# Kernel tuning notes

Hardware: AMD Instinct MI355X
Metric: run time of the kernel (lower is better)

The kernel has to match this reference:

```python
"""One hybrid decoder layer (Hymba-style parallel head groups) over all SEQ positions.

Mixing sub-layer: adaLN-modulated pre-RMSNorm -> ONE combined input projection whose columns
are partitioned between a MoBA head group (8 heads) and an NSA head group (8 query heads, 2 KV
groups, three branches with their own K/V) -> per-head outputs concatenated -> ONE output projection
-> adaLN gate -> residual. Channel sub-layer: adaLN-modulated pre-RMSNorm -> SwiGLU FFN -> gate -> residual.
T5 relative-position bias (one table shared across layers) on all softmax logits except NSA's
compressed branch (which carries its own learned intra-block position embedding). QK-norm everywhere.

Inputs: x (BATCH, SEQ, D_MODEL), c (BATCH, D_MODEL), parameters stacked over DEPTH.
Output: (BATCH, SEQ, D_MODEL).
"""
import math
import jax, jax.numpy as jnp
from jax import lax
import numpy as np

D_MODEL = 1024
BATCH = 4
SEQ = 8192
DEPTH = 1

HEAD_DIM = 64
N_HEADS = D_MODEL // HEAD_DIM
H_A = N_HEADS // 2
H_B = N_HEADS - H_A
G_B = 2
R_B = H_B // G_B
BLK_A = 256
TOPK_A = 3
QC_A = 32
CMP_LEN = 32
CMP_STRIDE = 16
CMP_HIDDEN = 256
SEL_BLK = 64
SEL_TOPK = 16
WINDOW = 512
QC_B = 64
N_BUCKETS = 32
MAX_DIST = 128
FFN_HIDDEN = ((8 * D_MODEL // 3 + 255) // 256) * 256
ADA_CHUNKS = 6
PAD_MULT = 256
W_IN_COLS = 3 * H_A * HEAD_DIM + H_B * HEAD_DIM + 6 * G_B * HEAD_DIM + 3 * H_B
NEG = -1e30
BIG = 1e9
EPS = 1e-6


def rmsnorm(x, g):
    xf = x.astype(jnp.float32)
    y = xf * lax.rsqrt(jnp.mean(xf * xf, axis=-1, keepdims=True) + EPS)
    return (y * g.astype(jnp.float32)).astype(x.dtype)


def t5_bucket(dist):
    max_exact = N_BUCKETS // 2
    d = jnp.maximum(dist, 0)
    df = jnp.maximum(d, 1).astype(jnp.float32)
    large = max_exact + (jnp.log(df / max_exact) / math.log(MAX_DIST / max_exact)
                         * (N_BUCKETS - max_exact)).astype(jnp.int32)
    large = jnp.minimum(large, N_BUCKETS - 1)
    return jnp.where(d < max_exact, d, large)


def masked_softmax(logits, mask):
    z = jnp.where(mask, logits.astype(jnp.float32), NEG)
    p = jax.nn.softmax(z, axis=-1)
    return jnp.where(mask, p, 0.0)


def moba_attention(q, k, v, tab):
    B, H, Sp, D = q.shape
    nb = Sp // BLK_A
    n_sel = max(1, min(TOPK_A, nb - 1))
    scale = D ** -0.5
    kb = k.reshape(B, H, nb, BLK_A, D)
    vb = v.reshape(B, H, nb, BLK_A, D)
    kmean = jnp.mean(kb.astype(jnp.float32), axis=3)
    bi = jnp.arange(B)[:, None, None, None]
    hi = jnp.arange(H)[None, :, None, None]
    blk_ids = jnp.arange(nb)
    offs = jnp.arange(BLK_A)
    n_chunks = Sp // QC_A
    q_chunks = q.reshape(B, H, n_chunks, QC_A, D).transpose(2, 0, 1, 3, 4)

    def chunk(args):
        ci, qc = args
        pos_q = ci * QC_A + jnp.arange(QC_A)
        own = (ci * QC_A) // BLK_A
        s = jnp.einsum('bhqd,bhnd->bhqn', qc.astype(jnp.float32), kmean)
        s = jnp.where(blk_ids < own, s, -jnp.inf)
        top_s, top_i = lax.top_k(s, n_sel)
        sel_ok = jnp.isfinite(top_s)
        kg = kb[bi, hi, top_i]
        vg = vb[bi, hi, top_i]
        key_pos = top_i[..., None] * BLK_A + offs
        l_sel = jnp.einsum('bhqd,bhqnkd->bhqnk', qc, kg).astype(jnp.float32) * scale
        l_sel = l_sel + tab[hi[..., None], t5_bucket(pos_q[:, None, None] - key_pos)]
        l_sel = l_sel.reshape(B, H, QC_A, n_sel * BLK_A)
        m_sel = jnp.broadcast_to(sel_ok[..., None], (B, H, QC_A, n_sel, BLK_A)).reshape(B, H, QC_A, n_sel * BLK_A)
        k_own = lax.dynamic_slice_in_dim(k, own * BLK_A, BLK_A, axis=2)
        v_own = lax.dynamic_slice_in_dim(v, own * BLK_A, BLK_A, axis=2)
        own_pos = own * BLK_A + offs
        l_own = jnp.einsum('bhqd,bhkd->bhqk', qc, k_own).astype(jnp.float32) * scale
        l_own = l_own + tab[:, t5_bucket(pos_q[:, None] - own_pos[None, :])]
        m_own = jnp.broadcast_to(own_pos[None, :] <= pos_q[:, None], l_own.shape)
        p = masked_softmax(jnp.concatenate([l_sel, l_own], axis=-1),
                           jnp.concatenate([m_sel, m_own], axis=-1)).astype(v.dtype)
        p_sel, p_own = p[..., :n_sel * BLK_A], p[..., n_sel * BLK_A:]
        return (jnp.einsum('bhqk,bhqkd->bhqd', p_sel, vg.reshape(B, H, QC_A, n_sel * BLK_A, D))
                + jnp.einsum('bhqk,bhkd->bhqd', p_own, v_own))

    out = lax.map(chunk, (jnp.arange(n_chunks), q_chunks))
    return out.transpose(1, 0, 3, 2, 4).reshape(B, Sp, H * D)


def compress(kv, pe, w1, w2):
    B, G, Sp, D = kv.shape
    n_cmp = (Sp - CMP_LEN) // CMP_STRIDE + 1
    idx = jnp.arange(n_cmp)[:, None] * CMP_STRIDE + jnp.arange(CMP_LEN)[None, :]
    blocks = kv[:, :, idx] + pe
    hid = jax.nn.gelu(blocks.reshape(B, G, n_cmp, CMP_LEN * D) @ w1)
    return hid @ w2


def nsa_attention(q, k_cmp, v_cmp, k_sel, v_sel, k_win, v_win, gates, tab):
    B, G, R, Sp, D = q.shape
    scale = D ** -0.5
    n_cmp = k_cmp.shape[2]
    nb = Sp // SEL_BLK
    n_sel = min(SEL_TOPK, nb)
    cmp_end = jnp.arange(n_cmp) * CMP_STRIDE + CMP_LEN - 1
    cs = jnp.arange(n_cmp)[:, None] * CMP_STRIDE
    ss = jnp.arange(nb)[None, :] * SEL_BLK
    overlap = ((cs < ss + SEL_BLK) & (cs + CMP_LEN > ss)).astype(jnp.float32)
    ksb = k_sel.reshape(B, G, nb, SEL_BLK, D)
    vsb = v_sel.reshape(B, G, nb, SEL_BLK, D)
    k_win_p = jnp.pad(k_win, ((0, 0), (0, 0), (WINDOW, 0), (0, 0)))
    v_win_p = jnp.pad(v_win, ((0, 0), (0, 0), (WINDOW, 0), (0, 0)))
    bi = jnp.arange(B)[:, None, None, None]
    gi = jnp.arange(G)[None, :, None, None]
    hb = jnp.arange(H_B).reshape(1, G, R, 1, 1)
    blk_ids = jnp.arange(nb)
    offs = jnp.arange(SEL_BLK)
    win_offs = jnp.arange(WINDOW + QC_B)
    n_chunks = Sp // QC_B
    q_chunks = q.reshape(B, G, R, n_chunks, QC_B, D).transpose(3, 0, 1, 2, 4, 5)
    g_chunks = gates.reshape(B, G, R, n_chunks, QC_B, 3).transpose(3, 0, 1, 2, 4, 5)

    def chunk(args):
        ci, qc, gc = args
        pos_q = ci * QC_B + jnp.arange(QC_B)
        l_c = jnp.einsum('bgrqd,bgnd->bgrqn', qc, k_cmp).astype(jnp.float32) * scale
        p_c = masked_softmax(l_c, cmp_end[None, :] <= pos_q[:, None])
        o_c = jnp.einsum('bgrqn,bgnd->bgrqd', p_c.astype(v_cmp.dtype), v_cmp)
        imp = jnp.einsum('bgrqn,nj->bgqj', p_c, overlap)
        cur = pos_q // SEL_BLK
        ok = blk_ids[None, :] <= cur[:, None]
        forced = (blk_ids[None, :] == 0) | (blk_ids[None, :] == cur[:, None]) | (blk_ids[None, :] == cur[:, None] - 1)
        score = jnp.where(ok, jnp.where(forced, BIG, imp), -jnp.inf)
        top_s, top_i = lax.top_k(score, n_sel)
        sel_ok = jnp.isfinite(top_s)
        kg = ksb[bi, gi, top_i]
        vg = vsb[bi, gi, top_i]
        n_keys = n_sel * SEL_BLK
        key_pos = (top_i[..., None] * SEL_BLK + offs).reshape(B, G, QC_B, n_keys)
        l_s = jnp.einsum('bgrqd,bgqnkd->bgrqnk', qc, kg).reshape(B, G, R, QC_B, n_keys).astype(jnp.float32) * scale
        l_s = l_s + tab[hb, t5_bucket(pos_q[:, None] - key_pos)[:, :, None]]
        m_s = ((key_pos <= pos_q[:, None]) & jnp.repeat(sel_ok, SEL_BLK, axis=-1))[:, :, None]
        p_s = masked_softmax(l_s, m_s).astype(v_sel.dtype)
        o_s = jnp.einsum('bgrqk,bgqkd->bgrqd', p_s, vg.reshape(B, G, QC_B, n_keys, D))
        kw = lax.dynamic_slice_in_dim(k_win_p, ci * QC_B, WINDOW + QC_B, axis=2)
        vw = lax.dynamic_slice_in_dim(v_win_p, ci * QC_B, WINDOW + QC_B, axis=2)
        w_pos = ci * QC_B - WINDOW + win_offs
        dist = pos_q[:, None] - w_pos[None, :]
        m_w = (dist >= 0) & (dist < WINDOW) & (w_pos[None, :] >= 0)
        l_w = jnp.einsum('bgrqd,bgkd->bgrqk', qc, kw).astype(jnp.float32) * scale
        l_w = l_w + tab[:, t5_bucket(dist)].reshape(G, R, QC_B, WINDOW + QC_B)
        p_w = masked_softmax(l_w, m_w).astype(v_win.dtype)
        o_w = jnp.einsum('bgrqk,bgkd->bgrqd', p_w, vw)
        return gc[..., 0:1] * o_c + gc[..., 1:2] * o_s + gc[..., 2:3] * o_w

    out = lax.map(chunk, (jnp.arange(n_chunks), q_chunks, g_chunks))
    return out.transpose(1, 0, 4, 2, 3, 5).reshape(B, Sp, G * R * D)


def setup_inputs(seed: int = 0) -> dict:
    key = jax.random.key(seed)
    ks = jax.random.split(key, 24)
    L, D, DH = DEPTH, D_MODEL, HEAD_DIM

    def nrm(k, shape, s):
        return jax.random.normal(k, shape, jnp.float32) * s

    def gain(k, shape):
        return 1.0 + 0.05 * jax.random.normal(k, shape, jnp.float32)

    return {
        'x': nrm(ks[0], (BATCH, SEQ, D), 1.0),
        'c': nrm(ks[1], (BATCH, D), 1.0),
        'rel_bias': nrm(ks[2], (N_BUCKETS, N_HEADS), 0.5),
        'w_ada': nrm(ks[3], (L, D, ADA_CHUNKS * D), 0.5 * D ** -0.5),
        'b_ada': nrm(ks[4], (L, ADA_CHUNKS * D), 0.01),
        'g_mix': gain(ks[5], (L, D)),
        'w_in': nrm(ks[6], (L, D, W_IN_COLS), D ** -0.5),
        'q_norm_a': gain(ks[7], (L, DH)),
        'k_norm_a': gain(ks[8], (L, DH)),
        'q_norm_b': gain(ks[9], (L, DH)),
        'k_norm_cmp': gain(ks[10], (L, DH)),
        'k_norm_sel': gain(ks[11], (L, DH)),
        'k_norm_win': gain(ks[12], (L, DH)),
        'cmp_pe_k': nrm(ks[13], (L, CMP_LEN, DH), 0.5),
        'cmp_w1_k': nrm(ks[14], (L, CMP_LEN * DH, CMP_HIDDEN), (CMP_LEN * DH) ** -0.5),
        'cmp_w2_k': nrm(ks[15], (L, CMP_HIDDEN, DH), CMP_HIDDEN ** -0.5),
        'cmp_pe_v': nrm(ks[16], (L, CMP_LEN, DH), 0.5),
        'cmp_w1_v': nrm(ks[17], (L, CMP_LEN * DH, CMP_HIDDEN), (CMP_LEN * DH) ** -0.5),
        'cmp_w2_v': nrm(ks[18], (L, CMP_HIDDEN, DH), CMP_HIDDEN ** -0.5),
        'w_out': nrm(ks[19], (L, D, D), D ** -0.5),
        'g_ffn': gain(ks[20], (L, D)),
        'w_gu': nrm(ks[21], (L, D, 2 * FFN_HIDDEN), D ** -0.5),
        'w_down': nrm(ks[22], (L, FFN_HIDDEN, D), FFN_HIDDEN ** -0.5),
    }


def reference(x, c, rel_bias, w_ada, b_ada, g_mix, w_in, q_norm_a, k_norm_a, q_norm_b,
              k_norm_cmp, k_norm_sel, k_norm_win, cmp_pe_k, cmp_w1_k, cmp_w2_k,
              cmp_pe_v, cmp_w1_v, cmp_w2_v, w_out, g_ffn, w_gu, w_down):
    B, S, D = x.shape
    DH = HEAD_DIM
    Sp = -(-S // PAD_MULT) * PAD_MULT
    tab = rel_bias.T
    tab_a, tab_b = tab[:H_A], tab[H_A:]
    sizes = [H_A * DH] * 3 + [H_B * DH] + [G_B * DH] * 6 + [3 * H_B]
    split_at = [int(v) for v in np.cumsum(sizes)[:-1]]

    def heads_a(t):
        return t.reshape(B, Sp, H_A, DH).transpose(0, 2, 1, 3)

    def kv_heads(t):
        return t.reshape(B, Sp, G_B, DH).transpose(0, 2, 1, 3)

    for l in range(DEPTH):
        mod = jax.nn.silu(c) @ w_ada[l] + b_ada[l]
        sh_m, sc_m, gt_m, sh_f, sc_f, gt_f = jnp.split(mod, ADA_CHUNKS, axis=-1)
        h = rmsnorm(x, g_mix[l]) * (1.0 + sc_m[:, None]) + sh_m[:, None]
        h = jnp.pad(h, ((0, 0), (0, Sp - S), (0, 0)))
        proj = h @ w_in[l]
        qa, ka, va, qb, kc, vc, ksl, vsl, kwn, vwn, gl = jnp.split(proj, split_at, axis=-1)
        qa = rmsnorm(heads_a(qa), q_norm_a[l])
        ka = rmsnorm(heads_a(ka), k_norm_a[l])
        o_a = moba_attention(qa, ka, heads_a(va), tab_a)
        qb = rmsnorm(qb.reshape(B, Sp, G_B, R_B, DH).transpose(0, 2, 3, 1, 4), q_norm_b[l])
        k_cmp = rmsnorm(compress(kv_heads(kc), cmp_pe_k[l], cmp_w1_k[l], cmp_w2_k[l]), k_norm_cmp[l])
        v_cmp = compress(kv_heads(vc), cmp_pe_v[l], cmp_w1_v[l], cmp_w2_v[l])
        k_s = rmsnorm(kv_heads(ksl), k_norm_sel[l])
        k_w = rmsnorm(kv_heads(kwn), k_norm_win[l])
        gates = jax.nn.sigmoid(gl.reshape(B, Sp, G_B, R_B, 3).transpose(0, 2, 3, 1, 4))
        o_b = nsa_attention(qb, k_cmp, v_cmp, k_s, kv_heads(vsl), k_w, kv_heads(vwn), gates, tab_b)
        mix = jnp.concatenate([o_a, o_b], axis=-1)[:, :S]
        x = x + gt_m[:, None] * (mix @ w_out[l])
        h = rmsnorm(x, g_ffn[l]) * (1.0 + sc_f[:, None]) + sh_f[:, None]
        gate, up = jnp.split(h @ w_gu[l], 2, axis=-1)
        x = x + gt_f[:, None] * ((jax.nn.silu(gate) * up) @ w_down[l])
    return x
```

## Files before the change

kernel.hip:

```cpp
#include <hip/hip_runtime.h>
#include <hip/hip_cooperative_groups.h>
#include <cstdint>
#include <cstdio>
namespace cg = cooperative_groups;
#define HYBRID 0
namespace pg8 {
#define PG8_LAS __attribute__((address_space(3)))
typedef unsigned short bf16_t;
typedef short bf16x8 __attribute__((ext_vector_type(8)));
typedef float f32x4 __attribute__((ext_vector_type(4)));
typedef unsigned u32x4 __attribute__((ext_vector_type(4)));
constexpr int BM = 256, BK = 64, HALF = 128, HTB = HALF * BK * 2  , STAGE_BYTES = 8 * HTB, NXCD = 8, WGM = 8;

__host__ __device__ __forceinline__ int lds_byte(int r, int c) { const int st = (r >> 4) * 2 + (c >> 5), rr = r & 15, cc = c & 31, ob = rr * 64 + cc * 2; return st * 1024 + (ob ^ (((ob >> 9) & 1) << 5)); }
__host__ __device__ __forceinline__ void stage_rc(int b, int& R, int& C) { const int st = b / 1024, sb = b % 1024, swz = sb ^ (((sb >> 9) & 1) << 5); R = (st >> 1) * 16 + swz / 64; C = (st & 1) * 32 + (swz % 64) / 2; }
__host__ __device__ __forceinline__ int perm32(int rho) { const int n = rho >> 4, i = rho & 15; return 8 * (i >> 2) + 4 * n + (i & 3); }

struct Unit { int pm, pn; };
struct Gemm { const bf16_t* A; const bf16_t* Bt; int M, N, K; };

struct StaticOrder {
    int nM, nN, nwg, G, c;
    __host__ __device__ void init(int M, int N, int G_, int c_) { nM = M / BM; nN = N / BM; nwg = nM * nN; G = G_; c = c_; }
    __host__ __device__ bool next(int i, Unit& u) const {
        const long L = (long)i * G + c; if (L >= nwg) return false;
        int wgid = (int)L; { const int q = nwg / NXCD, r = nwg % NXCD, xcd = wgid % NXCD, off = wgid / NXCD; wgid = (xcd < r ? xcd * (q + 1) : r * (q + 1) + (xcd - r) * q) + off; }
        const int nig = WGM * nN, gid = wgid / nig, fm = gid * WGM, gsz = (nM - fm) < WGM ? (nM - fm) : WGM;
        u.pm = fm + ((wgid % nig) % gsz); u.pn = (wgid % nig) / gsz; return true;
    }
    __device__ __forceinline__ void a_ready(const Unit&) const {}
    __device__ __forceinline__ void done(const Unit&) const {}
};

__device__ __forceinline__ unsigned cvt_pk_bf16(float lo, float hi) { unsigned r; asm volatile("v_cvt_pk_bf16_f32 %0, %1, %2" : "=v"(r) : "v"(lo), "v"(hi)); return r; }
typedef float f32x2 __attribute__((ext_vector_type(2)));
template <class Epi, class Sched, bool ALIGN_EPI = false, bool SP2 = false>
__device__ __forceinline__ void gemm_phase(PG8_LAS unsigned char* lds, const Gemm g, const Sched& S, const Epi& E) {
    const int tid = threadIdx.x, wid = __builtin_amdgcn_readfirstlane(tid >> 6), lane = tid & 63, wr = wid >> 2, wc = wid & 3, fr = lane & 15, fq = lane >> 4;
    const int K = g.K, nt = K / BK;
    unsigned voffA[2], voffB[2];
#pragma unroll
    for (int i = 0; i < 2; ++i) { int R, C; stage_rc(tid * 16 + i * 8192, R, C); const int Rb = Epi::PERM ? ((R & ~31) + perm32(R & 31)) : R;
        voffA[i] = (unsigned)(R * K + C) * 2u; voffB[i] = (unsigned)(Rb * K + C) * 2u; }
    const size_t kstep = (size_t)(BK * 2);
    const size_t hstep = (size_t)HALF * K * 2;
    const size_t tstep = 2 * hstep;
    const unsigned ldsw = (unsigned)wid * 1024u;
    const int aoff = lds_byte(wr * 64 + fr, fq * 8), boff = lds_byte(wc * 32 + fr, fq * 8);
#define PG8_SA(b, h) (((b) * 2 + (h)) * HTB)
#define PG8_SB(b, h) ((4 + (b) * 2 + (h)) * HTB)
#define PG8_STAGE(bufoff, gbase, voff) do { _Pragma("unroll") for (int _i = 0; _i < 2; ++_i) \
        __builtin_amdgcn_global_load_lds((const unsigned*)((const char*)(gbase) + (voff)[_i]), (PG8_LAS unsigned*)(lds + (bufoff) + ldsw + _i * 8192), 16, 0, 0); } while (0)
#define PG8_LDA(dst, b, h) do { _Pragma("unroll") for (int m = 0; m < 4; ++m) _Pragma("unroll") for (int k = 0; k < 2; ++k) dst[m][k] = *(const PG8_LAS bf16x8*)(lds + PG8_SA(b, h) + aoff + m * 2048 + k * 1024); } while (0)
#define PG8_LDB(dst, b, h) do { _Pragma("unroll") for (int n = 0; n < 2; ++n) _Pragma("unroll") for (int k = 0; k < 2; ++k) dst[n][k] = *(const PG8_LAS bf16x8*)(lds + PG8_SB(b, h) + boff + n * 2048 + k * 1024); } while (0)
#define PG8_MMA(ai, bj, At, Bt) do { __builtin_amdgcn_s_setprio(1); _Pragma("unroll") for (int m = 0; m < 4; ++m) _Pragma("unroll") for (int n = 0; n < 2; ++n) _Pragma("unroll") for (int k = 0; k < 2; ++k) \
        acc[ai][bj][m][n] = __builtin_amdgcn_mfma_f32_16x16x32_bf16(Bt[n][k], At[m][k], acc[ai][bj][m][n], 0, 0, 0); __builtin_amdgcn_s_setprio(0); } while (0)
#define PG8_WAIT_V(n) asm volatile("s_waitcnt vmcnt(" #n ")" ::: "memory")
#define PG8_WAIT_L(n) asm volatile("s_waitcnt lgkmcnt(" #n ")" ::: "memory")
#define PG8_BAR __builtin_amdgcn_s_barrier()
#define PG8_SCHED __builtin_amdgcn_sched_barrier(0)
    Unit cur, nxt; int ui = 0;
    if (!S.next(0, cur)) return;
    f32x4 acc[2][2][4][2];
#pragma unroll
    for (int a = 0; a < 2; ++a)
#pragma unroll
        for (int b = 0; b < 2; ++b)
#pragma unroll
            for (int m = 0; m < 4; ++m)
#pragma unroll
                for (int n = 0; n < 2; ++n) acc[a][b][m][n] = (f32x4){0.f, 0.f, 0.f, 0.f};
    bf16x8 At[4][2], B0[2][2], B1[2][2];
    const char* cA = (const char*)g.A + (size_t)cur.pm * tstep; const char* cB = (const char*)g.Bt + (size_t)cur.pn * tstep;
    S.a_ready(cur);
    if constexpr (SP2) {
        PG8_STAGE(PG8_SB(0, 0), cB, voffB); PG8_STAGE(PG8_SB(0, 1), cB + hstep, voffB); PG8_STAGE(PG8_SA(0, 0), cA, voffA); PG8_STAGE(PG8_SA(0, 1), cA + hstep, voffA);
        if (wr == 1) PG8_BAR;
        PG8_WAIT_V(2); PG8_BAR;
        PG8_STAGE(PG8_SB(1, 0), cB + kstep, voffB); PG8_STAGE(PG8_SA(1, 0), cA + kstep, voffA); PG8_STAGE(PG8_SB(1, 1), cB + hstep + kstep, voffB);
        PG8_WAIT_V(6); PG8_BAR;
    } else {
        PG8_STAGE(PG8_SB(0, 0), cB, voffB); PG8_STAGE(PG8_SA(0, 0), cA, voffA); PG8_STAGE(PG8_SB(0, 1), cB + hstep, voffB); PG8_STAGE(PG8_SA(0, 1), cA + hstep, voffA);
        if (wr == 1) PG8_BAR;
        PG8_WAIT_V(4); PG8_BAR;
        PG8_STAGE(PG8_SB(1, 0), cB + kstep, voffB); PG8_STAGE(PG8_SA(1, 0), cA + kstep, voffA); PG8_STAGE(PG8_SB(1, 1), cB + hstep + kstep, voffB);
        PG8_WAIT_V(6); PG8_BAR;
    }
    for (;;) {
        const bool has_next = S.next(ui + 1, nxt);
        const char* nA = has_next ? (const char*)g.A + (size_t)nxt.pm * tstep : cA; const char* nB = has_next ? (const char*)g.Bt + (size_t)nxt.pn * tstep : cB;
        for (int t = 0; t < nt; t += 2) {
            const bool last = (t == nt - 2);
            const char* a1 = cA + (size_t)(t + 1) * kstep;
            const char* a2 = last ? nA : cA + (size_t)(t + 2) * kstep; const char* b2 = last ? nB : cB + (size_t)(t + 2) * kstep;
            const char* a3 = a2 + kstep; const char* b3 = b2 + kstep;
            if (last && has_next) S.a_ready(nxt);
            if constexpr (SP2) {
            PG8_LDB(B0, 0, 0); PG8_LDB(B1, 0, 1); PG8_SCHED; PG8_LDA(At, 0, 0); PG8_STAGE(PG8_SA(1, 1), a1 + hstep, voffA);
            PG8_WAIT_V(8); PG8_WAIT_L(0); PG8_BAR; PG8_MMA(0, 0, At, B0); PG8_MMA(0, 1, At, B1); PG8_BAR; PG8_SCHED;
            PG8_LDA(At, 0, 1); PG8_STAGE(PG8_SB(0, 0), b2, voffB); PG8_STAGE(PG8_SB(0, 1), b2 + hstep, voffB); PG8_STAGE(PG8_SA(0, 0), a2, voffA);
            PG8_WAIT_V(8); PG8_WAIT_L(0); PG8_BAR; PG8_MMA(1, 0, At, B0); PG8_MMA(1, 1, At, B1); PG8_BAR; PG8_SCHED;
            PG8_LDB(B0, 1, 0); PG8_LDB(B1, 1, 1); PG8_SCHED; PG8_LDA(At, 1, 0); PG8_STAGE(PG8_SA(0, 1), a2 + hstep, voffA);
            PG8_WAIT_V(8); PG8_WAIT_L(0); PG8_BAR; PG8_MMA(0, 0, At, B0); PG8_MMA(0, 1, At, B1); PG8_BAR; PG8_SCHED;
            PG8_LDA(At, 1, 1); PG8_STAGE(PG8_SB(1, 0), b3, voffB); PG8_STAGE(PG8_SB(1, 1), b3 + hstep, voffB); PG8_STAGE(PG8_SA(1, 0), a3, voffA);
            PG8_WAIT_V(8); PG8_WAIT_L(0); PG8_BAR; PG8_MMA(1, 0, At, B0); PG8_MMA(1, 1, At, B1); PG8_BAR; PG8_SCHED;
            } else {
            PG8_LDB(B0, 0, 0); PG8_SCHED; PG8_LDA(At, 0, 0); PG8_STAGE(PG8_SA(1, 1), a1 + hstep, voffA);
            PG8_WAIT_L(8); PG8_BAR; PG8_WAIT_L(0); PG8_MMA(0, 0, At, B0); PG8_BAR; PG8_SCHED;
            PG8_LDB(B1, 0, 1); PG8_STAGE(PG8_SB(0, 0), b2, voffB);
            PG8_BAR; PG8_WAIT_L(0); PG8_MMA(0, 1, At, B1); PG8_BAR;
            PG8_LDA(At, 0, 1); PG8_STAGE(PG8_SA(0, 0), a2, voffA);
            PG8_BAR; PG8_WAIT_L(0); PG8_MMA(1, 0, At, B0); PG8_BAR; PG8_SCHED;
            PG8_STAGE(PG8_SB(0, 1), b2 + hstep, voffB);
            PG8_WAIT_V(6); PG8_BAR; PG8_MMA(1, 1, At, B1); PG8_BAR;
            PG8_LDB(B0, 1, 0); PG8_SCHED; PG8_LDA(At, 1, 0); PG8_STAGE(PG8_SA(0, 1), a2 + hstep, voffA);
            PG8_WAIT_L(8); PG8_BAR; PG8_WAIT_L(0); PG8_MMA(0, 0, At, B0); PG8_BAR; PG8_SCHED;
            PG8_LDB(B1, 1, 1); PG8_STAGE(PG8_SB(1, 0), b3, voffB);
            PG8_BAR; PG8_WAIT_L(0); PG8_MMA(0, 1, At, B1); PG8_BAR;
            PG8_LDA(At, 1, 1); PG8_STAGE(PG8_SA(1, 0), a3, voffA);
            PG8_BAR; PG8_WAIT_L(0); PG8_MMA(1, 0, At, B0); PG8_BAR; PG8_SCHED;
            PG8_STAGE(PG8_SB(1, 1), b3 + hstep, voffB);
            PG8_WAIT_V(6); PG8_BAR; PG8_MMA(1, 1, At, B1); PG8_BAR;
            }
        }
        if constexpr (ALIGN_EPI) { if (wr == 0) PG8_BAR; }
        if constexpr (!Epi::AFTER_DRAIN) { E(acc, cur, wr, wc, fr, fq); S.done(cur); }
        if (!has_next) break;
#pragma unroll
        for (int a = 0; a < 2; ++a)
#pragma unroll
            for (int b = 0; b < 2; ++b)
#pragma unroll
                for (int m = 0; m < 4; ++m)
#pragma unroll
                    for (int n = 0; n < 2; ++n) acc[a][b][m][n] = (f32x4){0.f, 0.f, 0.f, 0.f};
        cur = nxt; cA = nA; cB = nB; ++ui;
        if constexpr (ALIGN_EPI) { if (wr == 1) PG8_BAR; }
    }
    PG8_WAIT_V(0);
    if constexpr (!ALIGN_EPI) { if (wr == 0) PG8_BAR; }
    PG8_BAR;
    if constexpr (Epi::AFTER_DRAIN) { E.fused(acc, cur, wr, wc, fr, fq, lds, wid, lane); S.done(cur); }
#undef PG8_SA
#undef PG8_SB
#undef PG8_STAGE
#undef PG8_LDA
#undef PG8_LDB
#undef PG8_MMA
#undef PG8_WAIT_V
#undef PG8_WAIT_L
#undef PG8_BAR
#undef PG8_SCHED
}
}
namespace pg8 {
typedef unsigned u32x2v __attribute__((ext_vector_type(2)));
constexpr int TOK_S = 8192;
constexpr float QK_EPS = 1e-6f;
constexpr float C2 = 0.125f * 1.4426950408889634f;
__device__ __forceinline__ float sigmoid_fast(float v) { return __builtin_amdgcn_rcpf(1.f + __builtin_amdgcn_exp2f(-1.4426950408889634f * v)); }
__device__ __forceinline__ float silu_fast(float v) { return v * __builtin_amdgcn_rcpf(1.f + __builtin_amdgcn_exp2f(-1.4426950408889634f * v)); }

struct EpiInProj {
    static constexpr bool PERM = true, AFTER_DRAIN = false;
    bf16_t* qkv;
    float* gates;
    float* kmean_part;
    const float *qna, *kna, *qnb, *knsel, *knwin;
    __device__ __forceinline__ void operator()(const f32x4 (&acc)[2][2][4][2], const Unit& u, int wr, int wc, int fr, int fq) const {
        const int slot = u.pn * 4 + wc;
        if (slot > 44) return;
        const int b = u.pm >> 5, blk = u.pm & 31, pos0 = blk * 256 + wr * 64 + fr;
        if (slot == 44) {
            if (fq < 3) {
#pragma unroll
                for (int ai = 0; ai < 2; ++ai)
#pragma unroll
                    for (int m = 0; m < 4; ++m) { const size_t tok = (size_t)b * TOK_S + pos0 + ai * HALF + m * 16; float* gp = gates + tok * 24 + 8 * fq;
                        const f32x4 v0 = acc[ai][0][m][0], v1 = acc[ai][0][m][1];
                        *(f32x4*)gp = (f32x4){sigmoid_fast(v0[0]), sigmoid_fast(v0[1]), sigmoid_fast(v0[2]), sigmoid_fast(v0[3])};
                        *(f32x4*)(gp + 4) = (f32x4){sigmoid_fast(v1[0]), sigmoid_fast(v1[1]), sigmoid_fast(v1[2]), sigmoid_fast(v1[3])}; }
            }
            return;
        }
        const float* gain = nullptr; float qscale = 1.f; bool is_ka = false; bf16_t* dst;
        constexpr size_t BIG = (size_t)4 * 8 * TOK_S * 64, SMALL = (size_t)4 * 2 * TOK_S * 64;
        if (slot < 32) { const int kind = slot >> 3, head = slot & 7; dst = qkv + kind * BIG + ((size_t)(b * 8 + head) * TOK_S) * 64;
            if (kind == 0) { gain = qna; qscale = C2; } else if (kind == 1) { gain = kna; is_ka = true; } else if (kind == 3) { gain = qnb; qscale = C2; } }
        else { const int kind = (slot - 32) >> 1, g = slot & 1; dst = qkv + 4 * BIG + kind * SMALL + ((size_t)(b * 2 + g) * TOK_S) * 64;
            if (kind == 2) gain = knsel; else if (kind == 4) gain = knwin; }
        float gv[16];
#pragma unroll
        for (int i = 0; i < 16; ++i) gv[i] = gain ? gain[(i >> 3) * 32 + 8 * fq + (i & 7)] * qscale : 1.f;
        float cs[16];
#pragma unroll
        for (int i = 0; i < 16; ++i) cs[i] = 0.f;
#pragma unroll
        for (int ai = 0; ai < 2; ++ai)
#pragma unroll
            for (int m = 0; m < 4; ++m) {
                float v[16];
#pragma unroll
                for (int bj = 0; bj < 2; ++bj)
#pragma unroll
                    for (int n = 0; n < 2; ++n)
#pragma unroll
                        for (int j = 0; j < 4; ++j) v[bj * 8 + n * 4 + j] = acc[ai][bj][m][n][j];
                if (gain) { float ss = 0.f;
#pragma unroll
                    for (int i = 0; i < 16; ++i) ss += v[i] * v[i];
                    ss += __shfl_xor(ss, 16); ss += __shfl_xor(ss, 32);
                    const float rs = rsqrtf(ss * (1.f / 64.f) + QK_EPS);
#pragma unroll
                    for (int i = 0; i < 16; ++i) v[i] *= rs * gv[i]; }
                if (is_ka) {
#pragma unroll
                    for (int i = 0; i < 16; ++i) cs[i] += v[i]; }
                bf16_t* rp = dst + (size_t)(pos0 + ai * HALF + m * 16) * 64 + 8 * fq;
                u32x4 w0, w1;
                w0.x = cvt_pk_bf16(v[0], v[1]); w0.y = cvt_pk_bf16(v[2], v[3]); w0.z = cvt_pk_bf16(v[4], v[5]); w0.w = cvt_pk_bf16(v[6], v[7]);
                w1.x = cvt_pk_bf16(v[8], v[9]); w1.y = cvt_pk_bf16(v[10], v[11]); w1.z = cvt_pk_bf16(v[12], v[13]); w1.w = cvt_pk_bf16(v[14], v[15]);
                *(u32x4*)rp = w0; *(u32x4*)(rp + 32) = w1;
            }
        if (is_ka) {
#pragma unroll
            for (int i = 0; i < 16; ++i) { float s = cs[i]; s += __shfl_xor(s, 1); s += __shfl_xor(s, 2); s += __shfl_xor(s, 4); s += __shfl_xor(s, 8); cs[i] = s; }
            if (fr == 0) { float* kp = kmean_part + ((size_t)((b * 8 + (slot & 7)) * 32 + blk) * 2 + wr) * 64 + 8 * fq;
                *(f32x4*)kp = (f32x4){cs[0], cs[1], cs[2], cs[3]}; *(f32x4*)(kp + 4) = (f32x4){cs[4], cs[5], cs[6], cs[7]};
                *(f32x4*)(kp + 32) = (f32x4){cs[8], cs[9], cs[10], cs[11]}; *(f32x4*)(kp + 36) = (f32x4){cs[12], cs[13], cs[14], cs[15]}; }
        }
    }
};
struct EpiOutProj {
    static constexpr bool PERM = true, AFTER_DRAIN = false;
    bf16_t* y; const float* gt;
    __device__ __forceinline__ void operator()(const f32x4 (&acc)[2][2][4][2], const Unit& u, int wr, int wc, int fr, int fq) const {
        const int b = u.pm >> 5; const int col0 = u.pn * BM + wc * 32 + 8 * fq; const float* gtb = gt + (size_t)b * 6144;
#pragma unroll
        for (int bj = 0; bj < 2; ++bj) { const int c = col0 + bj * HALF; const f32x4 g40 = *(const f32x4*)(gtb + c), g41 = *(const f32x4*)(gtb + c + 4);
#pragma unroll
            for (int ai = 0; ai < 2; ++ai)
#pragma unroll
                for (int m = 0; m < 4; ++m) { const size_t off = (size_t)(u.pm * BM + ai * HALF + wr * 64 + m * 16 + fr) * 1024 + c;
                    const f32x4 y0 = g40 * acc[ai][bj][m][0], y1 = g41 * acc[ai][bj][m][1];
                    u32x4 w; w.x = cvt_pk_bf16(y0[0], y0[1]); w.y = cvt_pk_bf16(y0[2], y0[3]); w.z = cvt_pk_bf16(y1[0], y1[1]); w.w = cvt_pk_bf16(y1[2], y1[3]);
                    *(u32x4*)(y + off) = w; } }
    }
};
struct EpiGateUp {
    static constexpr bool PERM = true, AFTER_DRAIN = false;
    bf16_t* act;
    __device__ __forceinline__ void operator()(const f32x4 (&acc)[2][2][4][2], const Unit& u, int wr, int wc, int fr, int fq) const {
        const int h0 = u.pn * 128 + wc * 32 + 8 * fq;
#pragma unroll
        for (int ai = 0; ai < 2; ++ai)
#pragma unroll
            for (int m = 0; m < 4; ++m) { const size_t row = (size_t)(u.pm * BM + ai * HALF + wr * 64 + m * 16 + fr);
                const f32x4 g0 = acc[ai][0][m][0], g1 = acc[ai][0][m][1], u0 = acc[ai][1][m][0], u1 = acc[ai][1][m][1];
                u32x4 w;
                w.x = cvt_pk_bf16(silu_fast(g0[0]) * u0[0], silu_fast(g0[1]) * u0[1]); w.y = cvt_pk_bf16(silu_fast(g0[2]) * u0[2], silu_fast(g0[3]) * u0[3]);
                w.z = cvt_pk_bf16(silu_fast(g1[0]) * u1[0], silu_fast(g1[1]) * u1[1]); w.w = cvt_pk_bf16(silu_fast(g1[2]) * u1[2], silu_fast(g1[3]) * u1[3]);
                *(u32x4*)(act + row * 2816 + h0) = w; }
    }
};
struct EpiDown {
    static constexpr bool PERM = true, AFTER_DRAIN = false;
    const float* x; const bf16_t* y; float* out; const float* gt;
    __device__ __forceinline__ void operator()(const f32x4 (&acc)[2][2][4][2], const Unit& u, int wr, int wc, int fr, int fq) const {
        const int b = u.pm >> 5; const int col0 = u.pn * BM + wc * 32 + 8 * fq; const float* gtb = gt + (size_t)b * 6144;
#pragma unroll
        for (int bj = 0; bj < 2; ++bj) { const int c = col0 + bj * HALF; const f32x4 g40 = *(const f32x4*)(gtb + c), g41 = *(const f32x4*)(gtb + c + 4);
#pragma unroll
            for (int ai = 0; ai < 2; ++ai)
#pragma unroll
                for (int m = 0; m < 4; ++m) { const size_t off = (size_t)(u.pm * BM + ai * HALF + wr * 64 + m * 16 + fr) * 1024 + c;
                    const f32x4 x0 = *(const f32x4*)(x + off), x1 = *(const f32x4*)(x + off + 4); const u32x4 yw = *(const u32x4*)(y + off);
                    const f32x4 y0 = {__builtin_bit_cast(float, yw.x << 16), __builtin_bit_cast(float, yw.x & 0xffff0000u), __builtin_bit_cast(float, yw.y << 16), __builtin_bit_cast(float, yw.y & 0xffff0000u)};
                    const f32x4 y1 = {__builtin_bit_cast(float, yw.z << 16), __builtin_bit_cast(float, yw.z & 0xffff0000u), __builtin_bit_cast(float, yw.w << 16), __builtin_bit_cast(float, yw.w & 0xffff0000u)};
                    *(f32x4*)(out + off) = (x0 + y0) + g40 * acc[ai][bj][m][0]; *(f32x4*)(out + off + 4) = (x1 + y1) + g41 * acc[ai][bj][m][1]; } }
    }
};
}
constexpr int NWAVES = 8, NTHREADS = 512;
constexpr int BATCH = 4, SEQ = 8192, DM = 1024, TOK = BATCH * SEQ, NIN = 2840, NIN_PAD = 3072, FF = 2816, NCMP = 511;
constexpr size_t MiB = 1u << 20;
constexpr size_t WS_CTL = 0, CTL_ZERO_BYTES = 64 * 1024;
constexpr size_t WS_MODP = 1 * MiB;
constexpr size_t WS_MOD = 2 * MiB;
constexpr size_t WS_CBP = 2 * MiB + 512 * 1024;
constexpr size_t WS_KMP = 3 * MiB;
constexpr size_t WS_BIAS2 = 4 * MiB;
constexpr size_t WS_SSP = 449 * MiB;
constexpr size_t WS_WIN = 6 * MiB, WS_WOUT = 12 * MiB, WS_WGU = 14 * MiB, WS_WDN = 25 * MiB;
constexpr size_t WS_W1K = 31 * MiB, WS_W1V = 32 * MiB, WS_W2K = 33 * MiB, WS_W2V = 33 * MiB + 64 * 1024;
constexpr size_t WS_KCMP = 34 * MiB, WS_VCMP = 35 * MiB;
constexpr size_t WS_GATES = 36 * MiB;
constexpr size_t WS_H = 40 * MiB;
constexpr size_t WS_MIX = 104 * MiB;
constexpr size_t WS_QKV = 168 * MiB;
constexpr size_t WS_ACT = WS_QKV;
constexpr size_t WS_END = 344 * MiB;
constexpr size_t WS_PARTO = 344 * MiB;
constexpr size_t WS_PARTL = 472 * MiB;
constexpr size_t WS_SELG = 476 * MiB;
constexpr size_t WS_Y = WS_PARTO;
constexpr size_t QKV_BIG = (size_t)4 * 8 * SEQ * 64, QKV_SMALL = (size_t)4 * 2 * SEQ * 64;
constexpr int RING_BYTES = 131072, LDS_BYTES = 147456;
constexpr int N_PHASES = 10;

#define GAS __attribute__((address_space(1)))
#define LAS __attribute__((address_space(3)))
typedef unsigned short bf16;
typedef unsigned v4u __attribute__((ext_vector_type(4)));
typedef float f32x4 __attribute__((ext_vector_type(4)));
#define LDS_WAIT() asm volatile("s_waitcnt lgkmcnt(0)" ::: "memory")
#define VM_WAIT() asm volatile("s_waitcnt vmcnt(0)" ::: "memory")
__device__ __forceinline__ unsigned f2bf(float f) { unsigned u = __builtin_bit_cast(unsigned, f); return (u + 0x7fffu + ((u >> 16) & 1u)) >> 16; }
__device__ __forceinline__ unsigned pk2(float lo, float hi) { return f2bf(lo) | (f2bf(hi) << 16); }
__device__ __forceinline__ float bf2f(bf16 v) { return __builtin_bit_cast(float, (unsigned)v << 16); }
__device__ __forceinline__ float wave_sum(float v) {
#pragma unroll
    for (int o = 1; o < 64; o <<= 1) v += __shfl_xor(v, o);
    return v;
}
struct Args { const float* in[23]; float* out; unsigned char* ws; int ph_lo, ph_hi; };
struct Frame { LAS unsigned char* lds; int tid, lane, wave, vcu, G; };

struct MapId { __device__ __forceinline__ size_t off(int n, int k, int K) const { return (size_t)n * K + k; } };
struct MapWin { __device__ __forceinline__ size_t off(int n, int k, int K) const { const int s = n >> 6, d = n & 63; return (size_t)(256 * (s >> 2) + 128 * (d >> 5) + 32 * (s & 3) + (d & 31)) * K + k; } };
struct MapWgu { __device__ __forceinline__ size_t off(int n, int k, int K) const { const int up = n >= FF, hdn = up ? n - FF : n; return (size_t)(256 * (hdn >> 7) + 128 * up + (hdn & 127)) * K + k; } };
struct MapFrag { __device__ __forceinline__ size_t off(int n, int k, int K) const { return ((size_t)((k >> 4) * 8 + (n >> 5)) * 64 + ((k >> 3) & 1) * 32 + (n & 31)) * 8 + (k & 7); } };
__device__ __forceinline__ void transpose_load(const float* __restrict__ W, int N, int item, int lane, f32x4 (&v)[16]) {
    const int nblk = (N + 63) / 64, kb = item / nblk, nb = item % nblk, k0 = 64 * kb, n0 = 64 * nb;
    const int nc = n0 + 4 * (lane & 15); const bool nin = nc < N;
#pragma unroll
    for (int i = 0; i < 16; ++i) { const int kk = 4 * i + (lane >> 4); v[i] = nin ? *(const GAS f32x4*)(W + (size_t)(k0 + kk) * N + nc) : (f32x4){0.f, 0.f, 0.f, 0.f}; }
}
template <class Map>
__device__ __forceinline__ void transpose_store(const f32x4 (&v)[16], int K, int N, bf16* WT, LAS float* scr, int item, int lane, const Map& map) {
    const int nblk = (N + 63) / 64, kb = item / nblk, nb = item % nblk, k0 = 64 * kb, n0 = 64 * nb;
#pragma unroll
    for (int i = 0; i < 16; ++i) { const int kk = 4 * i + (lane >> 4); LAS float* d = scr + (4 * (lane & 15)) * 68 + kk; d[0] = v[i][0]; d[68] = v[i][1]; d[136] = v[i][2]; d[204] = v[i][3]; }
    LDS_WAIT(); asm volatile("" ::: "memory");
    const int c = lane & 7;
#pragma unroll
    for (int j = 0; j < 8; ++j) { const int n = (lane >> 3) + 8 * j; const LAS float* s = scr + n * 68 + 8 * c;
        const f32x4 a = *(const LAS f32x4*)s, bq = *(const LAS f32x4*)(s + 4);
        v4u o; o.x = pk2(a[0], a[1]); o.y = pk2(a[2], a[3]); o.z = pk2(bq[0], bq[1]); o.w = pk2(bq[2], bq[3]);
        if (n0 + n < N) *(GAS v4u*)(WT + map.off(n0 + n, k0 + 8 * c, K)) = o; }
    LDS_WAIT(); asm volatile("" ::: "memory");
}
__device__ __forceinline__ float silu_acc(float v) { return v / (1.f + expf(-v)); }
__device__ __forceinline__ void phase_prologue_a(Frame& F, const Args& a) {
    LAS float* scr = (LAS float*)(F.lds + F.wave * 17408);
    const int gw = F.vcu * NWAVES + F.wave, NGW = F.G * NWAVES;
    unsigned char* ws = a.ws;
    constexpr int I_IN = (DM / 64) * ((NIN + 63) / 64), I_OUT = (DM / 64) * (DM / 64), I_GU = (DM / 64) * (2 * FF / 64), I_DN = (FF / 64) * (DM / 64), I_W1 = (2048 / 64) * (256 / 64), I_W2 = (256 / 64) * (64 / 64);
    constexpr int NITEMS = I_IN + I_OUT + I_GU + I_DN + 2 * I_W1 + 2 * I_W2;
    auto which = [&](int it, int& r) -> int { r = it;
        if (r < I_IN) return 0; r -= I_IN; if (r < I_OUT) return 1; r -= I_OUT; if (r < I_GU) return 2; r -= I_GU; if (r < I_DN) return 3; r -= I_DN;
        if (r < I_W1) return 4; r -= I_W1; if (r < I_W1) return 5; r -= I_W1; if (r < I_W2) return 6; r -= I_W2; return 7; };
    auto load = [&](int it, f32x4 (&v)[16]) { int r; const int m = which(it, r);
        const float* W = m == 0 ? a.in[6] : m == 1 ? a.in[19] : m == 2 ? a.in[21] : m == 3 ? a.in[22] : m == 4 ? a.in[14] : m == 5 ? a.in[17] : m == 6 ? a.in[15] : a.in[18];
        const int N = m == 0 ? NIN : m == 1 ? DM : m == 2 ? 2 * FF : m == 3 ? DM : m < 6 ? 256 : 64;
        transpose_load(W, N, r, F.lane, v); };
    auto store = [&](int it, const f32x4 (&v)[16]) { int r; const int m = which(it, r);
        if (m == 0) transpose_store(v, DM, NIN, (bf16*)(ws + WS_WIN), scr, r, F.lane, MapWin());
        else if (m == 1) transpose_store(v, DM, DM, (bf16*)(ws + WS_WOUT), scr, r, F.lane, MapId());
        else if (m == 2) transpose_store(v, DM, 2 * FF, (bf16*)(ws + WS_WGU), scr, r, F.lane, MapWgu());
        else if (m == 3) transpose_store(v, FF, DM, (bf16*)(ws + WS_WDN), scr, r, F.lane, MapId());
        else if (m == 4) transpose_store(v, 2048, 256, (bf16*)(ws + WS_W1K), scr, r, F.lane, MapFrag());
        else if (m == 5) transpose_store(v, 2048, 256, (bf16*)(ws + WS_W1V), scr, r, F.lane, MapFrag());
        else if (m == 6) transpose_store(v, 256, 64, (bf16*)(ws + WS_W2K), scr, r, F.lane, MapId());
        else transpose_store(v, 256, 64, (bf16*)(ws + WS_W2V), scr, r, F.lane, MapId()); };
    { f32x4 va[16], vb[16];
      if (gw < NITEMS) load(gw, va);
      for (int it = gw; it < NITEMS; it += 2 * NGW) {
          if (it + NGW < NITEMS) load(it + NGW, vb);
          store(it, va);
          if (it + 2 * NGW < NITEMS) load(it + 2 * NGW, va);
          if (it + NGW < NITEMS) store(it + NGW, vb); } }
    const float* c = a.in[1]; const float* w_ada = a.in[3]; float* modp = (float*)(ws + WS_MODP);
    for (int t = NGW - 1 - gw; t < 96 * 8; t += NGW) { const int cg_ = t % 96, ks = t / 96; const int n = cg_ * 64 + F.lane;
        float acc0 = 0.f, acc1 = 0.f, acc2 = 0.f, acc3 = 0.f;
#pragma unroll
        for (int i = 0; i < 8; ++i) { const int idx = F.lane + 64 * i, bb = idx >> 7, kk = idx & 127; scr[kk * 4 + bb] = silu_acc(c[bb * DM + ks * 128 + kk]); }
        LDS_WAIT(); asm volatile("" ::: "memory");
#pragma unroll 32
        for (int k = 0; k < 128; ++k) { const float w = w_ada[(size_t)(ks * 128 + k) * 6144 + n]; const f32x4 sv = *(const LAS f32x4*)(scr + 4 * k);
            acc0 += sv[0] * w; acc1 += sv[1] * w; acc2 += sv[2] * w; acc3 += sv[3] * w; }
        LDS_WAIT(); asm volatile("" ::: "memory");
        float* o = modp + (size_t)ks * 4 * 6144 + n; o[0] = acc0; o[6144] = acc1; o[2 * 6144] = acc2; o[3 * 6144] = acc3; }
    float* cbp = (float*)(ws + WS_CBP);
    for (int t = NGW / 2 - 1 - gw; t >= 0 && t < 256; t += NGW) { const int kv = t & 1, cg_ = (t >> 1) & 3, ic = t >> 3; const int n = cg_ * 64 + F.lane;
        const float* pe = kv ? a.in[16] : a.in[13]; const float* w1 = kv ? a.in[17] : a.in[14]; float acc = 0.f;
#pragma unroll 32
        for (int i = ic * 64; i < ic * 64 + 64; ++i) acc += pe[i] * w1[(size_t)i * 256 + n];
        cbp[(ic * 2 + kv) * 256 + n] = acc; }
}
template <bool ADDY>
__device__ __forceinline__ void norm_load4(Frame& F, int row0, const float* in, const bf16* yin, f32x4 (&v)[4][4], unsigned long long (&yw)[4][4]) {
#pragma unroll
    for (int r = 0; r < 4; ++r) { const int row = row0 + r; const GAS f32x4* xr = (const GAS f32x4*)(in + (size_t)row * DM) + F.lane;
#pragma unroll
        for (int j = 0; j < 4; ++j) v[r][j] = xr[64 * j];
        if (ADDY) { const GAS unsigned long long* yr = (const GAS unsigned long long*)(yin + (size_t)row * DM) + F.lane;
#pragma unroll
            for (int j = 0; j < 4; ++j) yw[r][j] = yr[64 * j]; } }
}
template <bool ADDY>
__device__ __forceinline__ void norm_rows(Frame& F, int blk, const float* in, const bf16* yin, const f32x4 (&gs)[4], const f32x4 (&sh)[4], bf16* out) {
    const int rowb = blk * 128 + F.wave * 16;
    f32x4 vn[4][4]; unsigned long long yn[4][4];
    norm_load4<ADDY>(F, rowb, in, yin, vn, yn);
    for (int i0 = 0; i0 < 16; i0 += 4) {
        f32x4 v[4][4]; float ss[4];
#pragma unroll
        for (int r = 0; r < 4; ++r)
#pragma unroll
            for (int j = 0; j < 4; ++j) { v[r][j] = vn[r][j];
                if (ADDY) { const unsigned lo = (unsigned)yn[r][j], hi = (unsigned)(yn[r][j] >> 32);
                    v[r][j] += (f32x4){__builtin_bit_cast(float, lo << 16), __builtin_bit_cast(float, lo & 0xffff0000u), __builtin_bit_cast(float, hi << 16), __builtin_bit_cast(float, hi & 0xffff0000u)}; } }
        if (i0 + 4 < 16) norm_load4<ADDY>(F, rowb + i0 + 4, in, yin, vn, yn);
#pragma unroll
        for (int r = 0; r < 4; ++r) { float s = 0.f;
#pragma unroll
            for (int j = 0; j < 4; ++j) s += (v[r][j].x * v[r][j].x + v[r][j].y * v[r][j].y) + (v[r][j].z * v[r][j].z + v[r][j].w * v[r][j].w);
            ss[r] = s; }
#pragma unroll
        for (int o_ = 1; o_ < 64; o_ <<= 1) {
#pragma unroll
            for (int r = 0; r < 4; ++r) ss[r] += __shfl_xor(ss[r], o_); }
#pragma unroll
        for (int r = 0; r < 4; ++r) { const int row = rowb + i0 + r; const float rs = rsqrtf(ss[r] * (1.f / DM) + 1e-6f);
            GAS unsigned long long* o8 = (GAS unsigned long long*)(out + (size_t)row * DM) + F.lane;
#pragma unroll
            for (int j = 0; j < 4; ++j) { const f32x4 y = v[r][j] * rs * gs[j] + sh[j]; o8[64 * j] = (unsigned long long)pk2(y.x, y.y) | ((unsigned long long)pk2(y.z, y.w) << 32); } }
    }
}
__device__ __forceinline__ void phase_prologue_b(Frame& F, const Args& a) {
    unsigned char* ws = a.ws; const float* modp = (const float*)(ws + WS_MODP); const float* b_ada = a.in[4];
    if (F.wave == 0) for (int cgp = F.vcu; cgp < 96; cgp += F.G) { const int n = cgp * 64 + F.lane; float* mod = (float*)(ws + WS_MOD);
        for (int b = 0; b < 4; ++b) { float s = 0.f;
#pragma unroll
            for (int ks = 0; ks < 8; ++ks) s += modp[((size_t)ks * 4 + b) * 6144 + n];
            mod[b * 6144 + n] = s + b_ada[n]; } }
    const float* g = a.in[5];
    for (int blk = F.vcu; blk < TOK / 128; blk += F.G) { const int b = blk >> 6;
    f32x4 gs[4], sh[4];
#pragma unroll
    for (int j = 0; j < 4; ++j) { const int c0 = 4 * F.lane + 256 * j; f32x4 s0 = {0.f, 0.f, 0.f, 0.f}, s1 = {0.f, 0.f, 0.f, 0.f};
#pragma unroll
        for (int ks = 0; ks < 8; ++ks) { s0 += *(const f32x4*)(modp + ((size_t)ks * 4 + b) * 6144 + c0); s1 += *(const f32x4*)(modp + ((size_t)ks * 4 + b) * 6144 + DM + c0); }
        s0 += *(const f32x4*)(b_ada + c0); s1 += *(const f32x4*)(b_ada + DM + c0);
        sh[j] = s0; gs[j] = *(const f32x4*)(g + c0) * (s1 + 1.0f); }
    norm_rows<false>(F, blk, a.in[0], nullptr, gs, sh, (bf16*)(ws + WS_H)); }
}
__device__ __forceinline__ void phase_norm2(Frame& F, const Args& a) {
    unsigned char* ws = a.ws; const float* g = a.in[20];
    for (int blk = F.vcu; blk < TOK / 128; blk += F.G) { const int b = blk >> 6; const float* mod = (const float*)(ws + WS_MOD) + (size_t)b * 6144;
        f32x4 gs[4], sh[4];
#pragma unroll
        for (int j = 0; j < 4; ++j) { const int c0 = 4 * F.lane + 256 * j; sh[j] = *(const f32x4*)(mod + 3 * DM + c0); gs[j] = *(const f32x4*)(g + c0) * (*(const f32x4*)(mod + 4 * DM + c0) + 1.0f); }
        norm_rows<true>(F, blk, a.in[0], (const bf16*)(ws + WS_Y), gs, sh, (bf16*)(ws + WS_H)); }
}

__device__ __forceinline__ void phase_bias2(Frame& F, const Args& a) {
    unsigned char* ws = a.ws; const float* mod = (const float*)(ws + WS_MOD); const bf16* wt = (const bf16*)(ws + WS_WGU); float* bias2 = (float*)(ws + WS_BIAS2);
    const int gw = F.vcu * NWAVES + F.wave, NGW = F.G * NWAVES;
    f32x4 sh[4][4];
#pragma unroll
    for (int bb = 0; bb < 4; ++bb)
#pragma unroll
        for (int j = 0; j < 4; ++j) sh[bb][j] = *(const f32x4*)(mod + (size_t)bb * 6144 + 3 * DM + 16 * F.lane + 4 * j);
    for (int c = gw; c < 2 * FF; c += NGW) {
        const v4u w0 = *(const GAS v4u*)(wt + (size_t)c * DM + 16 * F.lane), w1 = *(const GAS v4u*)(wt + (size_t)c * DM + 16 * F.lane + 8);
        const unsigned wu[8] = {w0.x, w0.y, w0.z, w0.w, w1.x, w1.y, w1.z, w1.w};
        float s[4] = {0.f, 0.f, 0.f, 0.f};
#pragma unroll
        for (int j = 0; j < 4; ++j) { const float e0 = __builtin_bit_cast(float, wu[2 * j] << 16), e1 = __builtin_bit_cast(float, wu[2 * j] & 0xffff0000u), e2 = __builtin_bit_cast(float, wu[2 * j + 1] << 16), e3 = __builtin_bit_cast(float, wu[2 * j + 1] & 0xffff0000u);
#pragma unroll
            for (int bb = 0; bb < 4; ++bb) s[bb] += (sh[bb][j][0] * e0 + sh[bb][j][1] * e1) + (sh[bb][j][2] * e2 + sh[bb][j][3] * e3); }
#pragma unroll
        for (int bb = 0; bb < 4; ++bb) { const float t = wave_sum(s[bb]); if (F.lane == 0) bias2[(size_t)bb * 2 * FF + c] = t; }
    }
}
#define XB_TMO      128
#define XB_XCNT(j)  (256  + 64 * (j))
#define XB_XSUB(j)  (1280 + 64 * (j))
#define XB_XGEN(j)  (2304 + 64 * (j))
#define XB_TOP      3328
#define XB_TOPGEN   3392
#define XCD_BAR_WORDS 3456
#define XB_SPIN_CAP (1u << 18)

__device__ __forceinline__ unsigned xb_ld(unsigned* p)              { return __hip_atomic_load(p, __ATOMIC_RELAXED, __HIP_MEMORY_SCOPE_AGENT); }
__device__ __forceinline__ unsigned xb_add(unsigned* p, unsigned v) { return __hip_atomic_fetch_add(p, v, __ATOMIC_RELAXED, __HIP_MEMORY_SCOPE_AGENT); }
__device__ __forceinline__ unsigned xb_xcc_id() { return (unsigned)__builtin_amdgcn_s_getreg((3 << 11) | 20) & 0xFu; }
#define XB_SPIN(cond, bar) do { unsigned _sp = 0; while (cond) { __builtin_amdgcn_s_sleep(1); \
    if ((++_sp & 255u) == 0u) { if (xb_ld(&(bar)[XB_TMO])) break; if (_sp > XB_SPIN_CAP) { atomicAdd(&(bar)[XB_TMO], 1u); break; } } } } while (0)

struct XcdBarrier {
    unsigned* bar; unsigned x;
    volatile LAS unsigned* st;
};

__device__ __forceinline__ XcdBarrier xcd_barrier_post(unsigned* bar, volatile LAS unsigned* st) {
    XcdBarrier b; b.bar = bar; b.x = xb_xcc_id(); b.st = st;
    if (threadIdx.x == 0) (void)xb_add(&bar[XB_XCNT(b.x)], 1u);
    return b;
}
__device__ __forceinline__ void xcd_barrier_complete(unsigned* bar, unsigned x, unsigned& nloc, unsigned& nx) {
    const unsigned G = gridDim.x * gridDim.y * gridDim.z;
    unsigned sum, cnt, mine, sp = 0u;
    for (;;) {
        sum = 0u; cnt = 0u; mine = 0u;
#pragma unroll
        for (unsigned j = 0; j < 16; ++j) { const unsigned c = xb_ld(&bar[XB_XCNT(j)]); sum += c; cnt += (c > 0u) ? 1u : 0u; mine = (j == x) ? c : mine; }
        if (sum == G) break;
        __builtin_amdgcn_s_sleep(1);
        if ((++sp & 255u) == 0u) { if (xb_ld(&bar[XB_TMO])) break; if (sp > XB_SPIN_CAP) { atomicAdd(&bar[XB_TMO], 1u); break; } }
    }
    nloc = mine > 0u ? mine : 1u; nx = cnt > 0u ? cnt : 1u;
}

__device__ __forceinline__ void xcd_barrier(const XcdBarrier& b) {
    asm volatile("s_waitcnt vmcnt(0)" ::: "memory");
    __syncthreads();
    if (threadIdx.x == 0) {
        unsigned* bar = b.bar;
        __builtin_amdgcn_s_waitcnt(0);
        unsigned nloc = b.st[0], nx = b.st[1];
        if (nloc == 0u) { xcd_barrier_complete(bar, b.x, nloc, nx); b.st[0] = nloc; b.st[1] = nx; }
        const unsigned old = xb_add(&bar[XB_XSUB(b.x)], 1u);
        const unsigned gen = old / nloc;
        if (old + 1u == (gen + 1u) * nloc) {
            __builtin_amdgcn_fence(__ATOMIC_RELEASE, "agent");
            asm volatile("s_waitcnt vmcnt(0)" ::: "memory");
            const unsigned og = xb_add(&bar[XB_TOP], 1u);
            const unsigned tg = og / nx;
            if (og + 1u == (tg + 1u) * nx) xb_add(&bar[XB_TOPGEN], 1u);
            else XB_SPIN(xb_ld(&bar[XB_TOPGEN]) == tg, bar);
            __builtin_amdgcn_fence(__ATOMIC_ACQUIRE, "agent");
            xb_add(&bar[XB_XGEN(b.x)], 1u);
            asm volatile("s_waitcnt vmcnt(0)" ::: "memory");
        } else {
            XB_SPIN(xb_ld(&bar[XB_XGEN(b.x)]) == gen, bar);
            __builtin_amdgcn_fence(__ATOMIC_ACQUIRE, "agent");
            asm volatile("s_waitcnt vmcnt(0)" ::: "memory");
        }
    }
    __syncthreads();
}
#define ATT_NS att
#ifndef ATT_ABL
#define ATT_ABL 0
#endif
#ifndef ATT_STAGGER
#define ATT_STAGGER 0
#endif
#ifndef ATT_SLEEP
#define ATT_SLEEP 24
#endif
namespace ATT_NS {
using bf16x8 = __attribute__((ext_vector_type(8))) short;
using s16x4 = __attribute__((ext_vector_type(4))) short;
using f32x16 = __attribute__((ext_vector_type(16))) float;
using u32x4 = __attribute__((ext_vector_type(4))) unsigned;
typedef LAS const char* lds_cptr;
typedef short v4i16_t __attribute__((ext_vector_type(4)));
constexpr int SLOT = 16384, NSLOT = 4, LDS_OST = 65536, LDS_IMP = 100608, LDS_SELM = 135680, LDS_MISC = 136704, LDS_WSF = 136960, LDS_LUTG = 139008  , LDS_ATT_END = 147200;
constexpr int LUT_PITCH = 116;
constexpr int IMP_PITCH = 136, IMP_PLANE = 64 * IMP_PITCH + 4, IMP_REG1 = 64;
constexpr float LOG2E = 1.4426950408889634f;
#define MFMA32(a, b, c) __builtin_amdgcn_mfma_f32_32x32x16_bf16(a, b, c, 0, 0, 0)
#define ATT_WAIT_BAR(N) asm volatile("s_waitcnt vmcnt(" #N ") lgkmcnt(0)\n\ts_barrier" ::: "memory")
__device__ __forceinline__ void glds16(const void* gsrc, unsigned lds_dst) { unsigned keep;
    asm volatile("s_mov_b32 %0, m0\n\ts_mov_b32 m0, %2\n\ts_nop 0\n\tglobal_load_lds_dwordx4 %1, off\n\ts_mov_b32 m0, %0" : "=&s"(keep) : "v"(gsrc), "s"(lds_dst) : "memory"); }
typedef float f32x2_t __attribute__((ext_vector_type(2))); typedef __bf16 bf16x2_t __attribute__((ext_vector_type(2)));
__device__ __forceinline__ unsigned cvtpk(float lo, float hi) { f32x2_t v = {lo, hi}; bf16x2_t b = __builtin_convertvector(v, bf16x2_t); return __builtin_bit_cast(unsigned, b); }
__device__ __forceinline__ s16x4 vtr(lds_cptr p) { return __builtin_bit_cast(s16x4, __builtin_amdgcn_ds_read_tr16_b64_v4i16((LAS v4i16_t*)p)); }
__device__ __forceinline__ int t5_bucket(int d) {
    if (d < 16) return d;
    int b = 16;
    b += (d >= 19); b += (d >= 21); b += (d >= 24); b += (d >= 27); b += (d >= 31); b += (d >= 35); b += (d >= 40); b += (d >= 46);
    b += (d >= 52); b += (d >= 59); b += (d >= 67); b += (d >= 77); b += (d >= 87); b += (d >= 99); b += (d >= 113);
    return b;
}
struct Ctx { LAS char* lds; int wid; int lane, r32, hi; };
__device__ __forceinline__ int fresh_lane() { int l; asm volatile("v_mbcnt_lo_u32_b32 %0, -1, 0\n\tv_mbcnt_hi_u32_b32 %0, -1, %0" : "=v"(l)); return l; }
__device__ __forceinline__ Ctx make_ctx(LAS unsigned char* lds, int tid) {
    Ctx c; c.lds = (LAS char*)lds; c.wid = __builtin_amdgcn_readfirstlane(tid >> 6); c.lane = tid & 63; c.r32 = c.lane & 31; c.hi = c.lane >> 5; return c;
}
template <bool HASV, class QK, class SM>
__device__ __forceinline__ void run_stream(const Ctx& c, const bf16* Kb, const bf16* Vb, int t0, int t1, QK&& qk, SM&& sm) {
    const int n = t1 - t0; if (n <= 0) return;
    const int lane = fresh_lane(), r32 = lane & 31, hi = lane >> 5; const unsigned lds0 = (unsigned)(uintptr_t)c.lds;
    const bf16* ks = Kb + ((8 * c.wid + (lane >> 3)) * 64 + (((lane & 7) ^ (((8 * c.wid + (lane >> 3)) >> 1) & 7)) << 3)); const bf16* vs = Vb + ((16 * (c.wid & 3) + (lane >> 2)) * 64 + (c.wid >> 2) * 32 + (lane & 3) * 8);
    const unsigned kdst = lds0 + c.wid * 1024, vdst = lds0 + 8192 + c.wid * 1024;
    const lds_cptr kp0 = (lds_cptr)c.lds + r32 * 128;
    const lds_cptr vp0 = (lds_cptr)c.lds + 8192 + ((lane >> 4) & 1) * 32 + (lane & 3) * 8 + (4 * hi + ((lane & 15) >> 2)) * 64;
#define ATT_ISSUE(t, so) do { if (ATT_ABL & 4) break; glds16(ks + (size_t)(t) * 4096, (unsigned)__builtin_amdgcn_readfirstlane(kdst + (so))); if (HASV) glds16(vs + (size_t)(t) * 4096, (unsigned)__builtin_amdgcn_readfirstlane(vdst + (so))); } while (0)
    ATT_ISSUE(t0, 0); if (n > 1) ATT_ISSUE(t0 + 1, SLOT);
    const bool late = ATT_STAGGER && __builtin_amdgcn_readfirstlane(c.wid) >= 4;
    f32x16 s0 = {}, s1 = {};
    int slot = 0, slotp = 3 * SLOT, slot2 = 2 * SLOT;
    if (!late) {
        for (int i = 0; i < n; ++i) {
            if (i + 1 < n) { if (HASV) ATT_WAIT_BAR(2); else ATT_WAIT_BAR(1); } else ATT_WAIT_BAR(0);
            if (i + 2 < n) ATT_ISSUE(t0 + i + 2, slot2);
            if (!(ATT_ABL & 1)) qk(t0 + i, kp0 + slot, s0, s1); if (!(ATT_ABL & 2)) sm(t0 + i, vp0 + slot, s0, s1);
            slot = (slot == 3 * SLOT) ? 0 : slot + SLOT; slot2 = (slot2 == 3 * SLOT) ? 0 : slot2 + SLOT;
        }
    } else {
        for (int i = 0; i < n; ++i) {
            if (i + 1 < n) { if (HASV) ATT_WAIT_BAR(2); else ATT_WAIT_BAR(1); } else ATT_WAIT_BAR(0);
            if (i + 2 < n) ATT_ISSUE(t0 + i + 2, slot2);
            if (i > 0 && !(ATT_ABL & 2)) sm(t0 + i - 1, vp0 + slotp, s0, s1);
            if (!(ATT_ABL & 1)) qk(t0 + i, kp0 + slot, s0, s1);
            slotp = slot; slot = (slot == 3 * SLOT) ? 0 : slot + SLOT; slot2 = (slot2 == 3 * SLOT) ? 0 : slot2 + SLOT;
        }
        if (!(ATT_ABL & 2)) sm(t0 + n - 1, vp0 + slotp, s0, s1);
    }
    asm volatile("s_waitcnt lgkmcnt(0)\n\ts_barrier" ::: "memory");
#undef ATT_ISSUE
}
template <class FN1, class FN2>
__device__ __forceinline__ void run_stream_pairs(const Ctx& c, const bf16* Kb, const bf16* Vb, int t0, int t1, FN1&& fn1, FN2&& fn2) {
    const int n = t1 - t0; if (n <= 0) return;
    const int lane = fresh_lane(), r32 = lane & 31, hi = lane >> 5; const unsigned lds0 = (unsigned)(uintptr_t)c.lds;
    const bf16* ks = Kb + ((8 * c.wid + (lane >> 3)) * 64 + (((lane & 7) ^ (((8 * c.wid + (lane >> 3)) >> 1) & 7)) << 3)); const bf16* vs = Vb + ((16 * (c.wid & 3) + (lane >> 2)) * 64 + (c.wid >> 2) * 32 + (lane & 3) * 8);
    const unsigned kdst = lds0 + c.wid * 1024, vdst = lds0 + 8192 + c.wid * 1024;
    const lds_cptr kp0 = (lds_cptr)c.lds + r32 * 128;
    const lds_cptr vp0 = (lds_cptr)c.lds + 8192 + ((lane >> 4) & 1) * 32 + (lane & 3) * 8 + (4 * hi + ((lane & 15) >> 2)) * 64;
#define ATT_ISSUE1(t, so) do { glds16(ks + (size_t)(t) * 4096, (unsigned)__builtin_amdgcn_readfirstlane(kdst + (so))); glds16(vs + (size_t)(t) * 4096, (unsigned)__builtin_amdgcn_readfirstlane(vdst + (so))); } while (0)
    ATT_ISSUE1(t0, 0); if (n > 1) ATT_ISSUE1(t0 + 1, SLOT);
    int base = 0;
    for (int i = 0; i < n; i += 2) {
        ATT_WAIT_BAR(0);
        const int nb = 2 * SLOT - base;
        if (i + 2 < n) ATT_ISSUE1(t0 + i + 2, nb); if (i + 3 < n) ATT_ISSUE1(t0 + i + 3, nb + SLOT);
        if (i + 1 < n) fn2(t0 + i, kp0 + base, vp0 + base, kp0 + base + SLOT, vp0 + base + SLOT); else fn1(t0 + i, kp0 + base, vp0 + base);
        base = nb;
    }
    asm volatile("s_waitcnt lgkmcnt(0)\n\ts_barrier" ::: "memory");
#undef ATT_ISSUE1
}
__device__ __forceinline__ void qk_tile(f32x16& s0, f32x16& s1, lds_cptr kp, const bf16x8 (&qr)[4]) {
    bf16x8 kf[8];
    { const int l = fresh_lane(), f = ((l & 31) >> 1) & 7, hi = l >> 5;
#pragma unroll
      for (int d0 = 0; d0 < 4; ++d0) { const int off = ((2 * d0 + hi) ^ f) << 4; kf[2 * d0] = *(const LAS bf16x8*)(kp + off); kf[2 * d0 + 1] = *(const LAS bf16x8*)(kp + 4096 + off); } }
    const f32x16 z = {};
    s0 = MFMA32(kf[0], qr[0], z); s1 = MFMA32(kf[1], qr[0], z);
#pragma unroll
    for (int d0 = 1; d0 < 4; ++d0) { s0 = MFMA32(kf[2 * d0], qr[d0], s0); s1 = MFMA32(kf[2 * d0 + 1], qr[d0], s1); }
}
template <bool MASK>
__device__ __forceinline__ void pv_tile(f32x16 (&o)[2], lds_cptr vp, const f32x16& p0, const f32x16& p1, unsigned mask) {
    if (ATT_ABL & 8) { o[0][0] += p0[0] + p1[5]; return; }
    u32x4 pw0 = {cvtpk(p0[0], p0[1]), cvtpk(p0[2], p0[3]), cvtpk(p0[4], p0[5]), cvtpk(p0[6], p0[7])}, pw1 = {cvtpk(p0[8], p0[9]), cvtpk(p0[10], p0[11]), cvtpk(p0[12], p0[13]), cvtpk(p0[14], p0[15])};
    u32x4 pw2 = {cvtpk(p1[0], p1[1]), cvtpk(p1[2], p1[3]), cvtpk(p1[4], p1[5]), cvtpk(p1[6], p1[7])}, pw3 = {cvtpk(p1[8], p1[9]), cvtpk(p1[10], p1[11]), cvtpk(p1[12], p1[13]), cvtpk(p1[14], p1[15])};
    if (MASK) { pw0 &= mask; pw1 &= mask; pw2 &= mask; pw3 &= mask; }
    if (ATT_ABL & 64) { o[0] = MFMA32(__builtin_bit_cast(bf16x8, pw0), __builtin_bit_cast(bf16x8, pw1), o[0]); o[1] = MFMA32(__builtin_bit_cast(bf16x8, pw2), __builtin_bit_cast(bf16x8, pw3), o[1]); return; }
    s16x4 vlo[8], vhi[8];
#pragma unroll
    for (int i = 0; i < 8; ++i) { vlo[i] = vtr(vp + ((i >> 2) * 4096 + (i & 3) * 1024)); vhi[i] = vtr(vp + ((i >> 2) * 4096 + (i & 3) * 1024 + 512)); }
#define ATT_VFR(i) (bf16x8){vlo[i][0], vlo[i][1], vlo[i][2], vlo[i][3], vhi[i][0], vhi[i][1], vhi[i][2], vhi[i][3]}
    o[0] = MFMA32(__builtin_bit_cast(bf16x8, pw0), ATT_VFR(0), o[0]); o[1] = MFMA32(__builtin_bit_cast(bf16x8, pw0), ATT_VFR(4), o[1]);
    o[0] = MFMA32(__builtin_bit_cast(bf16x8, pw1), ATT_VFR(1), o[0]); o[1] = MFMA32(__builtin_bit_cast(bf16x8, pw1), ATT_VFR(5), o[1]);
    o[0] = MFMA32(__builtin_bit_cast(bf16x8, pw2), ATT_VFR(2), o[0]); o[1] = MFMA32(__builtin_bit_cast(bf16x8, pw2), ATT_VFR(6), o[1]);
    o[0] = MFMA32(__builtin_bit_cast(bf16x8, pw3), ATT_VFR(3), o[0]); o[1] = MFMA32(__builtin_bit_cast(bf16x8, pw3), ATT_VFR(7), o[1]);
#undef ATT_VFR
}
#define ATT_SB() __builtin_amdgcn_sched_barrier(0)
struct KF { bf16x8 f[8]; };
struct VF { s16x4 lo[8], hi[8]; };
struct PW4 { u32x4 w0, w1, w2, w3; };
__device__ __forceinline__ void ld_k(KF& k, lds_cptr kp) {
    const int l = fresh_lane(), f = ((l & 31) >> 1) & 7, hi = l >> 5;
#pragma unroll
    for (int d0 = 0; d0 < 4; ++d0) { const int off = ((2 * d0 + hi) ^ f) << 4; k.f[2 * d0] = *(const LAS bf16x8*)(kp + off); k.f[2 * d0 + 1] = *(const LAS bf16x8*)(kp + 4096 + off); } }
__device__ __forceinline__ void qk_mfma(f32x16& s0, f32x16& s1, const KF& k, const bf16x8 (&qr)[4]) {
    const f32x16 z = {};
    s0 = MFMA32(k.f[0], qr[0], z); s1 = MFMA32(k.f[1], qr[0], z);
#pragma unroll
    for (int d0 = 1; d0 < 4; ++d0) { s0 = MFMA32(k.f[2 * d0], qr[d0], s0); s1 = MFMA32(k.f[2 * d0 + 1], qr[d0], s1); } }
__device__ __forceinline__ void ld_v(VF& v, lds_cptr vp) {
#pragma unroll
    for (int i = 0; i < 8; ++i) { v.lo[i] = vtr(vp + ((i >> 2) * 4096 + (i & 3) * 1024)); v.hi[i] = vtr(vp + ((i >> 2) * 4096 + (i & 3) * 1024 + 512)); } }
__device__ __forceinline__ PW4 pack4(const f32x16& p0, const f32x16& p1, unsigned mask) { PW4 w;
    w.w0 = (u32x4){cvtpk(p0[0], p0[1]), cvtpk(p0[2], p0[3]), cvtpk(p0[4], p0[5]), cvtpk(p0[6], p0[7])}; w.w1 = (u32x4){cvtpk(p0[8], p0[9]), cvtpk(p0[10], p0[11]), cvtpk(p0[12], p0[13]), cvtpk(p0[14], p0[15])};
    w.w2 = (u32x4){cvtpk(p1[0], p1[1]), cvtpk(p1[2], p1[3]), cvtpk(p1[4], p1[5]), cvtpk(p1[6], p1[7])}; w.w3 = (u32x4){cvtpk(p1[8], p1[9]), cvtpk(p1[10], p1[11]), cvtpk(p1[12], p1[13]), cvtpk(p1[14], p1[15])};
    w.w0 &= mask; w.w1 &= mask; w.w2 &= mask; w.w3 &= mask; return w; }
__device__ __forceinline__ void pv_mfma(f32x16 (&o)[2], const VF& v, const PW4& w) {
#define ATT_VF(i) (bf16x8){v.lo[i][0], v.lo[i][1], v.lo[i][2], v.lo[i][3], v.hi[i][0], v.hi[i][1], v.hi[i][2], v.hi[i][3]}
    o[0] = MFMA32(__builtin_bit_cast(bf16x8, w.w0), ATT_VF(0), o[0]); o[1] = MFMA32(__builtin_bit_cast(bf16x8, w.w0), ATT_VF(4), o[1]);
    o[0] = MFMA32(__builtin_bit_cast(bf16x8, w.w1), ATT_VF(1), o[0]); o[1] = MFMA32(__builtin_bit_cast(bf16x8, w.w1), ATT_VF(5), o[1]);
    o[0] = MFMA32(__builtin_bit_cast(bf16x8, w.w2), ATT_VF(2), o[0]); o[1] = MFMA32(__builtin_bit_cast(bf16x8, w.w2), ATT_VF(6), o[1]);
    o[0] = MFMA32(__builtin_bit_cast(bf16x8, w.w3), ATT_VF(3), o[0]); o[1] = MFMA32(__builtin_bit_cast(bf16x8, w.w3), ATT_VF(7), o[1]);
#undef ATT_VF
}
__device__ __forceinline__ float rowsum32(const f32x16& p0, const f32x16& p1) { if (ATT_ABL & 32) return p0[0]; float a = p0[0] + p1[0], b = p0[1] + p1[1];
#pragma unroll
    for (int r = 2; r < 16; r += 2) { a += p0[r]; asm volatile("" : "+v"(a)); b += p0[r + 1]; asm volatile("" : "+v"(b)); a += p1[r]; asm volatile("" : "+v"(a)); b += p1[r + 1]; asm volatile("" : "+v"(b)); }
    return a + b; }
__device__ __forceinline__ void hook_exp(f32x16& s0, f32x16& s1) {
    if (ATT_ABL & 16) return;
#pragma unroll
    for (int r = 0; r < 16; ++r) { s0[r] = __builtin_amdgcn_exp2f(s0[r]); s1[r] = __builtin_amdgcn_exp2f(s1[r]); } }
__device__ __forceinline__ void hook_near(f32x16& s0, f32x16& s1, int base, const LAS float* lut) {
    asm volatile("" : "+v"(base));
#pragma unroll
    for (int r = 0; r < 16; ++r) { const int d0 = base - ((r & 3) + 8 * (r >> 2)), d1 = d0 - 32;
        s0[r] = __builtin_amdgcn_exp2f(s0[r] + lut[min(max(d0, -1), 113) + 1]); s1[r] = __builtin_amdgcn_exp2f(s1[r] + lut[min(max(d1, -1), 113) + 1]); } }
__device__ __forceinline__ void hook_edge(f32x16& s0, f32x16& s1, int base, int win) {
    asm volatile("" : "+v"(base));
#pragma unroll
    for (int r = 0; r < 16; ++r) { const int d0 = base - ((r & 3) + 8 * (r >> 2)), d1 = d0 - 32;
        s0[r] = __builtin_amdgcn_exp2f(d0 < win ? s0[r] : -INFINITY); s1[r] = __builtin_amdgcn_exp2f(d1 < win ? s1[r] : -INFINITY); } }
__device__ __forceinline__ void hook_cmp(f32x16& s0, f32x16& s1, int nrel  , float cb) {
    asm volatile("" : "+v"(nrel));
#pragma unroll
    for (int r = 0; r < 16; ++r) { const int c0 = (r & 3) + 8 * (r >> 2);
        s0[r] = __builtin_amdgcn_exp2f(s0[r] + ((c0 <= nrel) ? cb : -INFINITY)); s1[r] = __builtin_amdgcn_exp2f(s1[r] + ((c0 + 32 <= nrel) ? cb : -INFINITY)); } }
__device__ __forceinline__ void row_factors(const Ctx& c, float f, float (&fr)[16]) {
    const int lane = fresh_lane(), r32 = lane & 31, hi = lane >> 5; LAS float* wsf = (LAS float*)(c.lds + LDS_WSF) + c.wid * 64;
    asm volatile("s_waitcnt lgkmcnt(0)" ::: "memory");
    if (hi == 0) wsf[r32] = f;
    asm volatile("s_waitcnt lgkmcnt(0)" ::: "memory");
#pragma unroll
    for (int r = 0; r < 16; ++r) fr[r] = wsf[(r & 3) + 8 * (r >> 2) + 4 * hi];
    asm volatile("s_waitcnt lgkmcnt(0)" ::: "memory");
}
__device__ __forceinline__ float pair_sum(float v) { auto rr = __builtin_amdgcn_permlane32_swap(__float_as_uint(v), __float_as_uint(v), false, false); return __uint_as_float(rr[0]) + __uint_as_float(rr[1]); }
template <class RowOff>
__device__ __forceinline__ void store_rows(const Ctx& c, const f32x16 (&o)[2], bf16* dst, RowOff&& rowoff) {
    LAS bf16* stg = (LAS bf16*)(c.lds + LDS_OST) + c.wid * 2048;
    const int lane = fresh_lane(), r32 = lane & 31, hi = lane >> 5;
#pragma unroll
    for (int r = 0; r < 16; ++r) { const int orow = (r & 3) + 8 * (r >> 2) + 4 * hi;
#pragma unroll
        for (int d0 = 0; d0 < 2; ++d0) stg[orow * 64 + d0 * 32 + r32] = (bf16)f2bf(o[d0][r]); }
    asm volatile("s_waitcnt lgkmcnt(0)" ::: "memory");
#pragma unroll
    for (int i = 0; i < 4; ++i) { const int row = i * 8 + (lane >> 3), ch = lane & 7; const u32x4 v = *(const LAS u32x4*)(stg + row * 64 + ch * 8); *(u32x4*)(dst + rowoff(row) + ch * 8) = v; }
    asm volatile("s_waitcnt lgkmcnt(0)" ::: "memory");
}
struct AttnPtrs { const bf16* qkv; const float* kmp; const float* gates; const bf16* kcmp; const bf16* vcmp; const float* rel_bias; bf16* mix; unsigned* selg; bf16* part_o; float* part_l; };

__device__ __forceinline__ void moba_kmean_frags(const AttnPtrs& P, int bh, int r32, int hi, bf16x8 (&kmf)[4]) {
    const float* kp = P.kmp + ((size_t)(bh * 32 + r32) * 2) * 64;
#pragma unroll
    for (int d0 = 0; d0 < 4; ++d0) { const f32x4 a0 = *(const f32x4*)(kp + d0 * 16 + hi * 8), a1 = *(const f32x4*)(kp + d0 * 16 + hi * 8 + 4), b0 = *(const f32x4*)(kp + 64 + d0 * 16 + hi * 8), b1 = *(const f32x4*)(kp + 64 + d0 * 16 + hi * 8 + 4);
        const f32x4 m0 = (a0 + b0) * (1.f / 256.f), m1 = (a1 + b1) * (1.f / 256.f);
        u32x4 w = {cvtpk(m0[0], m0[1]), cvtpk(m0[2], m0[3]), cvtpk(m1[0], m1[1]), cvtpk(m1[2], m1[3])}; kmf[d0] = __builtin_bit_cast(bf16x8, w); }
}
__device__ __forceinline__ unsigned moba_gate32(const bf16x8 (&kmf)[4], int i, const bf16x8 (&qr)[4], int hi) {
    unsigned selmask = 0u;
    if (i > 0) {
        f32x16 sg = {};
#pragma unroll
        for (int d0 = 0; d0 < 4; ++d0) sg = MFMA32(kmf[d0], qr[d0], sg);
        float v[16];
#pragma unroll
        for (int r = 0; r < 16; ++r) v[r] = ((r & 3) + 8 * (r >> 2) + 4 * hi < i) ? sg[r] : -INFINITY;
#pragma unroll
        for (int it = 0; it < 3; ++it) {
            float m = v[0]; int jb = 4 * hi;
#pragma unroll
            for (int r = 1; r < 16; ++r) { const int j = (r & 3) + 8 * (r >> 2) + 4 * hi; if (v[r] > m) { m = v[r]; jb = j; } }
            auto rm = __builtin_amdgcn_permlane32_swap(__float_as_uint(m), __float_as_uint(m), false, false);
            auto rj = __builtin_amdgcn_permlane32_swap((unsigned)jb, (unsigned)jb, false, false);
            const float mo = __uint_as_float(hi ? rm[0] : rm[1]); const int jo = (int)(hi ? rj[0] : rj[1]);
            const bool mine = (m > mo) || (m == mo && jb < jo);
            const float mw = mine ? m : mo; const int jw = mine ? jb : jo;
            if (mw > -INFINITY) { selmask |= 1u << jw;
#pragma unroll
                for (int r = 0; r < 16; ++r) if ((r & 3) + 8 * (r >> 2) + 4 * hi == jw) v[r] = -INFINITY; }
        }
    }
    return selmask;
}
__device__ __forceinline__ void moba_gate_phase(const AttnPtrs& P, int vcu, int G, int tid) {
    const int lane = tid & 63, r32 = lane & 31, hi = lane >> 5; const int wid = __builtin_amdgcn_readfirstlane(tid >> 6);
    for (int grp = vcu * 8 + wid; grp < 2048; grp += G * 8) { const int bh = grp >> 6;
        bf16x8 kmf[4]; moba_kmean_frags(P, bh, r32, hi, kmf);
        const bf16* QA = P.qkv + ((size_t)bh * SEQ) * 64;
        bf16x8 qr[4][4];
#pragma unroll
        for (int k = 0; k < 4; ++k) { const int idx = (grp & 63) * 4 + k, i = idx >> 3, w = idx & 7; const int qpos = 256 * i + 32 * w + r32;
#pragma unroll
            for (int d0 = 0; d0 < 4; ++d0) qr[k][d0] = *(const bf16x8*)(QA + (size_t)qpos * 64 + d0 * 16 + hi * 8); }
#pragma unroll
        for (int k = 0; k < 4; ++k) { const int idx = (grp & 63) * 4 + k, i = idx >> 3, w = idx & 7; const int qpos = 256 * i + 32 * w + r32;
            const unsigned m = moba_gate32(kmf, i, qr[k], hi);
            if (hi == 0) P.selg[(size_t)bh * SEQ + qpos] = m; } }
}
__device__ __forceinline__ void moba_past_item(const Ctx& c, const AttnPtrs& P, int b, int h, int j, int flags = 0) {
    const int bh = b * 8 + h, tid = threadIdx.x;
    const bf16* QA = P.qkv + ((size_t)bh * SEQ) * 64; const bf16* KA = QA + QKV_BIG + (size_t)256 * j * 64; const bf16* VA = QA + 2 * QKV_BIG + (size_t)256 * j * 64;
    const LAS float* lut = (const LAS float*)(c.lds + LDS_LUTG) + h * LUT_PITCH;
    { const int lane = fresh_lane(); const unsigned lds0 = (unsigned)(uintptr_t)c.lds;
      const bf16* ks = KA + ((8 * c.wid + (lane >> 3)) * 64 + (((lane & 7) ^ (((8 * c.wid + (lane >> 3)) >> 1) & 7)) << 3)); const bf16* vs = VA + ((16 * (c.wid & 3) + (lane >> 2)) * 64 + (c.wid >> 2) * 32 + (lane & 3) * 8);
#pragma unroll
      for (int tt = 0; tt < 4; ++tt) { glds16(ks + tt * 4096, (unsigned)__builtin_amdgcn_readfirstlane(lds0 + c.wid * 1024 + tt * SLOT)); glds16(vs + tt * 4096, (unsigned)__builtin_amdgcn_readfirstlane(lds0 + 8192 + c.wid * 1024 + tt * SLOT)); } }
    LAS unsigned short* list = (LAS unsigned short*)(c.lds + LDS_IMP);
    LAS unsigned* wcnt = (LAS unsigned*)(c.lds + LDS_MISC) + 8;
    const unsigned* sg = P.selg + (size_t)bh * SEQ;
    if (tid < 256) list[tid] = (unsigned short)((256 * j + tid) | (3 << 13));
    int total = 256;
    for (int base = (j + 1) * 256; base < SEQ; base += 2048) {
        const int q0 = base + 4 * tid; uint4 m4 = make_uint4(0u, 0u, 0u, 0u); if (q0 < SEQ) m4 = *(const uint4*)(sg + q0);
        const unsigned long long b0 = __ballot((m4.x >> j) & 1u), b1 = __ballot((m4.y >> j) & 1u), b2 = __ballot((m4.z >> j) & 1u), b3 = __ballot((m4.w >> j) & 1u);
        const int c0 = (int)__popcll(b0), c1 = (int)__popcll(b1), c2 = (int)__popcll(b2), c3 = (int)__popcll(b3);
        if ((tid & 63) == 0) wcnt[c.wid] = (unsigned)(c0 + c1 + c2 + c3);
        asm volatile("s_waitcnt vmcnt(0) lgkmcnt(0)\n\ts_barrier" ::: "memory");
        int off = total, tot = 0;
#pragma unroll
        for (int w = 0; w < 8; ++w) { const int v = (int)wcnt[w]; off += (w < c.wid) ? v : 0; tot += v; }
        const unsigned long long below = (1ull << (tid & 63)) - 1ull; const unsigned lowj = (1u << j) - 1u;
        if ((m4.x >> j) & 1u) list[off + __popcll(b0 & below)] = (unsigned short)((q0 + 0) | (__popc(m4.x & lowj) << 13)); off += c0;
        if ((m4.y >> j) & 1u) list[off + __popcll(b1 & below)] = (unsigned short)((q0 + 1) | (__popc(m4.y & lowj) << 13)); off += c1;
        if ((m4.z >> j) & 1u) list[off + __popcll(b2 & below)] = (unsigned short)((q0 + 2) | (__popc(m4.z & lowj) << 13)); off += c2;
        if ((m4.w >> j) & 1u) list[off + __popcll(b3 & below)] = (unsigned short)((q0 + 3) | (__popc(m4.w & lowj) << 13));
        total += tot;
        asm volatile("s_waitcnt lgkmcnt(0)\n\ts_barrier" ::: "memory");
    }
    total = __builtin_amdgcn_readfirstlane(total);
    { const int npad = (32 - (total & 31)) & 31; if (tid < npad) list[total + tid] = 0xFFFFu; }
    const int nchunks = (total + 31) >> 5;
    asm volatile("s_waitcnt vmcnt(0) lgkmcnt(0)\n\ts_barrier" ::: "memory");
    unsigned e_n = 0xFFFFu; bf16x8 qn[4];
    if (c.wid < nchunks) { const int l0 = fresh_lane(); e_n = list[32 * c.wid + (l0 & 31)]; const int q0 = (e_n != 0xFFFFu) ? (int)(e_n & 0x1FFFu) : SEQ - 1;
#pragma unroll
        for (int d0 = 0; d0 < 4; ++d0) qn[d0] = *(const bf16x8*)(QA + (size_t)q0 * 64 + d0 * 16 + (l0 >> 5) * 8); }
    if (!(flags & 64)) for (int ch = c.wid; ch < nchunks; ch += 8) {
        const int lane = fresh_lane(), r32 = lane & 31, hi = lane >> 5;
        const lds_cptr kp0 = (lds_cptr)c.lds + r32 * 128;
        const lds_cptr vp0 = (lds_cptr)c.lds + 8192 + ((lane >> 4) & 1) * 32 + (lane & 3) * 8 + (4 * hi + ((lane & 15) >> 2)) * 64;
        const unsigned e = e_n; const bool valid = e != 0xFFFFu; const int q = valid ? (int)(e & 0x1FFFu) : SEQ - 1;
        bf16x8 qr[4];
#pragma unroll
        for (int d0 = 0; d0 < 4; ++d0) qr[d0] = qn[d0];
        if (ch + 8 < nchunks) { e_n = list[32 * (ch + 8) + r32]; const int q1 = (e_n != 0xFFFFu) ? (int)(e_n & 0x1FFFu) : SEQ - 1;
#pragma unroll
            for (int d0 = 0; d0 < 4; ++d0) qn[d0] = *(const bf16x8*)(QA + (size_t)q1 * 64 + d0 * 16 + hi * 8); }
        const int ntt = (ch < 8) ? (ch >> 1) + 1 : 4;
        f32x16 o[2]; o[0] = f32x16{}; o[1] = f32x16{}; float l_reg = 0.f;
#pragma unroll 1
        for (int tt = 0; tt < ntt; ++tt) { f32x16 s0, s1; qk_tile(s0, s1, kp0 + tt * SLOT, qr);
            const int dq = q - (256 * j + 64 * tt);
            if (__any(valid && dq < 113 + 63)) hook_near(s0, s1, dq - 4 * hi, lut); else hook_exp(s0, s1);
            l_reg += rowsum32(s0, s1);
            pv_tile<false>(o, vp0 + tt * SLOT, s0, s1, 0u); }
        const float L = pair_sum(l_reg);
        if (hi == 0 && valid) P.part_l[((size_t)bh * SEQ + q) * 4 + (e >> 13)] = L;
        LAS bf16* stg = (LAS bf16*)(c.lds + LDS_OST) + c.wid * 2048;
#pragma unroll
        for (int r = 0; r < 16; ++r) { const int orow = (r & 3) + 8 * (r >> 2) + 4 * hi;
#pragma unroll
            for (int d0 = 0; d0 < 2; ++d0) stg[orow * 64 + d0 * 32 + r32] = (bf16)f2bf(o[d0][r]); }
        asm volatile("s_waitcnt lgkmcnt(0)" ::: "memory");
#pragma unroll
        for (int it = 0; it < 4; ++it) { const int row = it * 8 + (lane >> 3), chn = lane & 7; const unsigned e2 = list[32 * ch + row];
            const u32x4 v = *(const LAS u32x4*)(stg + row * 64 + chn * 8);
            if (e2 != 0xFFFFu) *(u32x4*)(P.part_o + (((size_t)bh * SEQ + (e2 & 0x1FFFu)) * 4 + (e2 >> 13)) * 64 + chn * 8) = v; }
        asm volatile("s_waitcnt lgkmcnt(0)" ::: "memory");
    }
    asm volatile("s_waitcnt lgkmcnt(0)\n\ts_barrier" ::: "memory");
}
__device__ __forceinline__ void moba_merge_pass(const AttnPtrs& P, int vcu, int G, int tid) {
    const int lane = tid & 63, h = lane >> 3, chn = lane & 7; const int wid = __builtin_amdgcn_readfirstlane(tid >> 6);
#pragma unroll 2
    for (int tok = vcu * 8 + wid; tok < TOK; tok += G * 8) { const int b = tok >> 13, q = tok & (SEQ - 1);
        const size_t qi = (size_t)(b * 8 + h) * SEQ + q;
        const unsigned sg = P.selg[qi]; const f32x4 l4 = *(const f32x4*)(P.part_l + qi * 4);
        u32x4 pv[4];
#pragma unroll
        for (int sidx = 0; sidx < 4; ++sidx) pv[sidx] = *(const u32x4*)(P.part_o + (qi * 4 + sidx) * 64 + chn * 8);
        const int ns = __popc(sg);
        float Lt = l4[3];
        f32x4 a0 = {__uint_as_float(pv[3].x << 16), __uint_as_float(pv[3].x & 0xffff0000u), __uint_as_float(pv[3].y << 16), __uint_as_float(pv[3].y & 0xffff0000u)};
        f32x4 a1 = {__uint_as_float(pv[3].z << 16), __uint_as_float(pv[3].z & 0xffff0000u), __uint_as_float(pv[3].w << 16), __uint_as_float(pv[3].w & 0xffff0000u)};
#pragma unroll
        for (int sidx = 0; sidx < 3; ++sidx) { const bool on = sidx < ns; const u32x4 w = pv[sidx];
            const unsigned wx = on ? w.x : 0u, wy = on ? w.y : 0u, wz = on ? w.z : 0u, ww = on ? w.w : 0u;
            Lt += on ? l4[sidx] : 0.f;
            a0 += (f32x4){__uint_as_float(wx << 16), __uint_as_float(wx & 0xffff0000u), __uint_as_float(wy << 16), __uint_as_float(wy & 0xffff0000u)};
            a1 += (f32x4){__uint_as_float(wz << 16), __uint_as_float(wz & 0xffff0000u), __uint_as_float(ww << 16), __uint_as_float(ww & 0xffff0000u)}; }
        const float inv = 1.f / Lt; a0 *= inv; a1 *= inv;
        const u32x4 w = {cvtpk(a0[0], a0[1]), cvtpk(a0[2], a0[3]), cvtpk(a1[0], a1[1]), cvtpk(a1[2], a1[3])};
        *(u32x4*)(P.mix + (size_t)tok * DM + h * 64 + chn * 8) = w; }
}

__device__ __forceinline__ void nsa_item(const Ctx& c, const AttnPtrs& P, int b, int g, int ci, int flags = 0) {
    const int ql = 8 * c.wid + (c.r32 >> 2), rh = c.r32 & 3, qpos = 64 * ci + ql, hb = 4 * g + rh;
    const int qw0 = 64 * ci + 8 * c.wid;
    const bf16* QB = P.qkv + 3 * QKV_BIG + ((size_t)(b * 8 + hb) * SEQ) * 64;
    const bf16* KS = P.qkv + 4 * QKV_BIG + 2 * QKV_SMALL + ((size_t)(b * 2 + g) * SEQ) * 64; const bf16* VS = KS + QKV_SMALL; const bf16* KW = KS + 2 * QKV_SMALL; const bf16* VW = KS + 3 * QKV_SMALL;
    const bf16* KC = P.kcmp + (size_t)(b * 2 + g) * 512 * 64; const bf16* VC = P.vcmp + (size_t)(b * 2 + g) * 512 * 64;
    bf16x8 qr[4];
#pragma unroll
    for (int d0 = 0; d0 < 4; ++d0) qr[d0] = *(const bf16x8*)(QB + (size_t)qpos * 64 + d0 * 16 + c.hi * 8);
    asm volatile("" : "+v"(qr[0]), "+v"(qr[1]), "+v"(qr[2]), "+v"(qr[3]));
    const LAS float* lut = (const LAS float*)(c.lds + LDS_LUTG) + (8 + hb) * LUT_PITCH;
    LAS float* imp = (LAS float*)(c.lds + LDS_IMP);
    LAS unsigned* selm = (LAS unsigned*)(c.lds + LDS_SELM);
    f32x16 o[2]; float l_reg; float fr[16];
    LAS float* park = (LAS float*)(c.lds + LDS_OST) + c.wid * 1024 + c.lane;
    LAS float* park1 = (LAS float*)(c.lds + LDS_IMP) + c.wid * 1024 + c.lane;
    const int nct = (4 * ci + 3 + 63) >> 6;
    const int nlim = (qpos >= 31) ? ((qpos - 31) >> 4) : -1;
    const int nlim_w = (qw0 >= 31) ? ((qw0 - 31) >> 4) : -1;
    LAS bf16* impt = (LAS bf16*)(c.lds + ((rh & 2) ? LDS_IMP : LDS_OST)) + ((rh & 2) ? IMP_REG1 : 0) + (rh & 1) * IMP_PLANE + ql * IMP_PITCH;
    l_reg = 0.f; o[0] = f32x16{}; o[1] = f32x16{};
    {
        float carry = 0.f;
        if (!(flags & 32)) run_stream<true>(c, KC, VC, 0, nct,
          [&](int t, lds_cptr kp, f32x16& s0, f32x16& s1) { qk_tile(s0, s1, kp, qr); },
          [&](int t, lds_cptr vp, f32x16& s0, f32x16& s1) {
            if (nlim_w - 64 * t >= 63) hook_exp(s0, s1); else hook_cmp(s0, s1, nlim - 64 * t - 4 * c.hi, 0.f);
            l_reg += rowsum32(s0, s1);
#pragma unroll
            for (int half = 0; half < 2; ++half) {
                float g4[4], e[4];
#pragma unroll
                for (int a = 0; a < 4; ++a) { const float x0 = half ? s1[4 * a] : s0[4 * a], x1 = half ? s1[4 * a + 1] : s0[4 * a + 1], x2 = half ? s1[4 * a + 2] : s0[4 * a + 2], x3 = half ? s1[4 * a + 3] : s0[4 * a + 3];
                    g4[a] = (x0 + x1) + (x2 + x3); e[a] = x3; }
                float x[4];
#pragma unroll
                for (int a = 0; a < 4; ++a) { auto rr = __builtin_amdgcn_permlane32_swap(__float_as_uint(e[a]), __float_as_uint(e[a]), false, false); x[a] = __uint_as_float(c.hi ? rr[0] : rr[1]); }
                const int jb = 16 * t + 8 * half;
                float iv[4];
                if (c.hi) {
#pragma unroll
                    for (int a = 0; a < 4; ++a) iv[a] = g4[a] + x[a]; }
                else { iv[0] = g4[0] + carry; iv[1] = g4[1] + x[0]; iv[2] = g4[2] + x[1]; iv[3] = g4[3] + x[2]; carry = x[3]; }
#pragma unroll
                for (int a = 0; a < 4; ++a) impt[jb + 2 * a + c.hi] = (bf16)f2bf(iv[a]);
            }
            pv_tile<false>(o, vp, s0, s1, 0u);
        });
    }
    const float Lc = pair_sum(l_reg); const float invLc = Lc > 0.f ? 1.f / Lc : 0.f;
    { LAS float* wsfw = (LAS float*)(c.lds + LDS_WSF) + c.wid * 64; if (c.hi == 0) wsfw[32 + c.r32] = invLc; }
    const float* gp = P.gates + ((size_t)b * SEQ + qpos) * 24 + hb * 3; float g0 = gp[0], g1 = gp[1], g2 = gp[2];
    {
        asm volatile("s_waitcnt lgkmcnt(0)\n\ts_barrier" ::: "memory");
        const int fl = fresh_lane(); const int qq = 8 * c.wid + (fl >> 3), cc = fl & 7;
        unsigned m0 = 0u, m1 = 0u, m2w = 0u, m3 = 0u;
        if (ci <= 15 || (flags & 16)) { m0 = (ci >= 31) ? 0xffffffffu : ((2u << ci) - 1u); }
        else {
            unsigned v[16];
            const LAS float* il = (const LAS float*)(c.lds + LDS_WSF) + c.wid * 64 + 32 + 4 * (fl >> 3);
            const float i0 = il[0], i1 = il[1], i2 = il[2], i3 = il[3];
            const LAS bf16* ta = (const LAS bf16*)(c.lds + LDS_OST) + qq * IMP_PITCH; const LAS bf16* tb = (const LAS bf16*)(c.lds + LDS_IMP) + IMP_REG1 + qq * IMP_PITCH;
#pragma unroll
            for (int k = 0; k < 16; ++k) { const int j = cc + 8 * k;
                const float val = (bf2f(ta[j]) * i0 + bf2f(ta[IMP_PLANE + j]) * i1) + (bf2f(tb[j]) * i2 + bf2f(tb[IMP_PLANE + j]) * i3);
                v[k] = (j >= 1 && j <= ci - 2) ? ((__float_as_uint(val) & ~127u) | (unsigned)(127 - j)) : 0u; }
            for (int it = 0; it < 13; ++it) {
                unsigned m = v[0];
#pragma unroll
                for (int k = 1; k < 16; ++k) m = max(m, v[k]);
#pragma unroll
                for (int sft = 1; sft < 8; sft <<= 1) m = max(m, (unsigned)__shfl_xor((int)m, sft));
                if (m != 0u) { const int jb = 127 - (int)(m & 127u); const unsigned bit = 1u << (jb & 31); const int wsel = jb >> 5;
                    m0 |= (wsel == 0) ? bit : 0u; m1 |= (wsel == 1) ? bit : 0u; m2w |= (wsel == 2) ? bit : 0u; m3 |= (wsel == 3) ? bit : 0u;
#pragma unroll
                    for (int k = 0; k < 16; ++k) v[k] = (v[k] == m) ? 0u : v[k]; }
            }
            m0 |= 1u;
#pragma unroll
            for (int z = 0; z < 2; ++z) { const int jf = ci - z; const unsigned bit = 1u << (jf & 31); const int wsel = jf >> 5;
                m0 |= (wsel == 0) ? bit : 0u; m1 |= (wsel == 1) ? bit : 0u; m2w |= (wsel == 2) ? bit : 0u; m3 |= (wsel == 3) ? bit : 0u; }
        }
        if (cc == 0) { selm[qq * 4 + 0] = m0; selm[qq * 4 + 1] = m1; selm[qq * 4 + 2] = m2w; selm[qq * 4 + 3] = m3; }
        asm volatile("s_waitcnt lgkmcnt(0)\n\ts_barrier" ::: "memory");
    }
    asm volatile("" : "+v"(g0), "+v"(g1), "+v"(g2));
    row_factors(c, g0 * invLc, fr);
#pragma unroll
    for (int r = 0; r < 16; ++r) { park[r * 64] = o[0][r] * fr[r]; park1[r * 64] = o[1][r] * fr[r]; }
    {
        const unsigned w0 = selm[ql * 4 + 0], w1 = selm[ql * 4 + 1], w2 = selm[ql * 4 + 2], w3 = selm[ql * 4 + 3];
        o[0] = f32x16{}; o[1] = f32x16{}; l_reg = 0.f;
        auto sel_pred = [&](int t) -> bool { const unsigned wsel = (t < 32) ? w0 : (t < 64) ? w1 : (t < 96) ? w2 : w3; return (wsel >> (t & 31)) & 1u; };
        auto sel_one = [&](int t, lds_cptr kp, lds_cptr vp) { const bool pred = sel_pred(t); if (!__any(pred)) return; const int key0 = 64 * t;
            f32x16 s0, s1; qk_tile(s0, s1, kp, qr);
            if (qw0 - key0 - 63 >= 113) { hook_exp(s0, s1); const float rs = rowsum32(s0, s1); l_reg += pred ? rs : 0.f;
                if (__all(pred)) pv_tile<false>(o, vp, s0, s1, 0u); else pv_tile<true>(o, vp, s0, s1, pred ? 0xffffffffu : 0u); }
            else { hook_near(s0, s1, qpos - key0 - 4 * c.hi, lut); const float rs = rowsum32(s0, s1); l_reg += pred ? rs : 0.f;
                if (__all(pred)) pv_tile<false>(o, vp, s0, s1, 0u); else pv_tile<true>(o, vp, s0, s1, pred ? 0xffffffffu : 0u); } };
        if (!(flags & 4)) run_stream_pairs(c, KS, VS, 0, ci + 1, sel_one,
            [&](int t, lds_cptr kpA, lds_cptr vpA, lds_cptr kpB, lds_cptr vpB) {
                if (qw0 - 64 * (t + 1) - 63 >= 113) {
                    const bool pa = sel_pred(t), pb = sel_pred(t + 1);
                    const bool xa = __any(pa), xb = __any(pb);
                    if (!xa && !xb) return;
                    if (!xb) { sel_one(t, kpA, vpA); return; }
                    if (!xa) { sel_one(t + 1, kpB, vpB); return; }
                    KF kA, kB; ld_k(kA, kpA); ATT_SB();
                    f32x16 a0, a1, b0, b1; qk_mfma(a0, a1, kA, qr); ATT_SB();
                    VF vA, vB; ld_k(kB, kpB); ld_v(vA, vpA); ATT_SB();
                    qk_mfma(b0, b1, kB, qr); hook_exp(a0, a1);
                    const float ra = rowsum32(a0, a1); const PW4 wa = pack4(a0, a1, pa ? 0xffffffffu : 0u); ATT_SB();
                    ld_v(vB, vpB); ATT_SB();
                    pv_mfma(o, vA, wa); hook_exp(b0, b1);
                    const float rb = rowsum32(b0, b1); const PW4 wb = pack4(b0, b1, pb ? 0xffffffffu : 0u); l_reg += (pa ? ra : 0.f) + (pb ? rb : 0.f); ATT_SB();
                    pv_mfma(o, vB, wb);
                } else { sel_one(t, kpA, vpA); sel_one(t + 1, kpB, vpB); } });
        const float Ls = pair_sum(l_reg);
        row_factors(c, g1 / Ls, fr);
#pragma unroll
        for (int r = 0; r < 16; ++r) { park[r * 64] += o[0][r] * fr[r]; park1[r * 64] += o[1][r] * fr[r]; }
    }
    {
        o[0] = f32x16{}; o[1] = f32x16{}; l_reg = 0.f;
        if (!(flags & 8)) run_stream<true>(c, KW, VW, ci >= 8 ? ci - 8 : 0, ci + 1,
            [&](int t, lds_cptr kp, f32x16& s0, f32x16& s1) { qk_tile(s0, s1, kp, qr); },
            [&](int t, lds_cptr vp, f32x16& s0, f32x16& s1) { const int key0 = 64 * t;
                if (qw0 - key0 - 63 < 113) hook_near(s0, s1, qpos - key0 - 4 * c.hi, lut); else if (qw0 + 7 - key0 >= 512) hook_edge(s0, s1, qpos - key0 - 4 * c.hi, 512); else hook_exp(s0, s1);
                l_reg += rowsum32(s0, s1);
                pv_tile<false>(o, vp, s0, s1, 0u); });
        const float Lw = pair_sum(l_reg);
        row_factors(c, g2 / Lw, fr);
#pragma unroll
        for (int r = 0; r < 16; ++r) { o[0][r] = park[r * 64] + o[0][r] * fr[r]; o[1][r] = park1[r * 64] + o[1][r] * fr[r]; }
        asm volatile("s_waitcnt lgkmcnt(0)" ::: "memory");
    }
    bf16* dst = P.mix + ((size_t)b * SEQ + 64 * ci + 8 * c.wid) * DM + 512 + g * 256;
    store_rows(c, o, dst, [](int row) { return (size_t)(row >> 2) * DM + (row & 3) * 64; });
    asm volatile("s_waitcnt lgkmcnt(0)\n\ts_barrier" ::: "memory");
}

__device__ __forceinline__ void attn_phase(LAS unsigned char* lds, const AttnPtrs& P, unsigned* qcounter, int flags) {
    Ctx c = make_ctx(lds, threadIdx.x);
    LAS unsigned* misc = (LAS unsigned*)(c.lds + LDS_MISC);
    { LAS float* lutg = (LAS float*)(c.lds + LDS_LUTG);
      for (int idx = threadIdx.x; idx < 16 * 115; idx += NTHREADS) { const int hh = idx / 115, d = idx % 115;
          lutg[hh * LUT_PITCH + d] = (d == 0) ? -INFINITY : (P.rel_bias[t5_bucket(d - 1) * 16 + hh] - P.rel_bias[31 * 16 + hh]) * LOG2E; }
      asm volatile("s_waitcnt vmcnt(0) lgkmcnt(0)\n\ts_barrier" ::: "memory"); }
    for (;;) {
        if (threadIdx.x == 0) misc[0] = __hip_atomic_fetch_add(qcounter, 1u, __ATOMIC_RELAXED, __HIP_MEMORY_SCOPE_AGENT);
        asm volatile("s_waitcnt vmcnt(0) lgkmcnt(0)\n\ts_barrier" ::: "memory");
        const unsigned k = misc[0];
        asm volatile("s_waitcnt lgkmcnt(0)\n\ts_barrier" ::: "memory");
        if (k >= 2048u) break;
        const bool is_mp = k >= 512u && k < 1536u;
        if (flags & (is_mp ? 2 : 1)) continue;
        if (k < 512u) { const int s_ = 127 - (int)(k >> 3), bg = k & 7; nsa_item(c, P, bg >> 1, bg & 1, s_, flags); }
        else if (k < 1536u) { const int kk = (int)k - 512, j = kk >> 5, bh = kk & 31; moba_past_item(c, P, bh >> 3, bh & 7, j, flags); }
        else { const int kk = (int)k - 1536; const int s_ = 63 - (kk >> 3), bg = kk & 7; nsa_item(c, P, bg >> 1, bg & 1, s_, flags); }
    }
}
#undef MFMA32
#undef ATT_WAIT_BAR
}
namespace cmpr {
using bf16x8 = __attribute__((ext_vector_type(8))) short;
using f32x16 = __attribute__((ext_vector_type(16))) float;
constexpr int HID_PITCH = 528;
__device__ __forceinline__ float gelu_tanh(float v) { const float u = fminf(fmaxf(0.7978845608028654f * (v + 0.044715f * v * v * v), -15.f), 15.f); const float e = __expf(2.f * u); return 0.5f * v * (1.f + (e - 1.f) / (e + 1.f)); }
__device__ __forceinline__ void compress_unit(LAS unsigned char* lds, int unit, const bf16* qkv, const bf16* w1k, const bf16* w1v, const bf16* w2k, const bf16* w2v, const float* cbp, const float* kncmp, bf16* kcmp, bf16* vcmp) {
    const int tid = threadIdx.x, lane = tid & 63, r32 = lane & 31, hi = lane >> 5; const int wid = __builtin_amdgcn_readfirstlane(tid >> 6);
    const int kv = unit & 1, u = (unit >> 1) & 15, bg = unit >> 5;
    const bf16* src = qkv + 4 * QKV_BIG + (kv ? QKV_SMALL : 0) + (size_t)bg * SEQ * 64;
    const bf16* w1 = kv ? w1v : w1k; const bf16* w2 = kv ? w2v : w2k;
    const int n0 = 32 * u;
    { const bf16* sp = src + (size_t)16 * n0 * 64;
      for (int ch = tid; ch < 4224; ch += NTHREADS) { v4u v = {0u, 0u, 0u, 0u}; if (16 * n0 + (ch >> 3) < SEQ) v = *(const GAS v4u*)(sp + (size_t)ch * 8);
          *(LAS v4u*)(lds + ((ch ^ ((ch >> 7) & 15)) << 4)) = v; } }
    asm volatile("s_waitcnt vmcnt(0) lgkmcnt(0)\n\ts_barrier" ::: "memory");
    const bf16* bp = w1 + ((size_t)wid * 64 + lane) * 8;
    f32x16 acc = {};
#pragma unroll 16
    for (int kk = 0; kk < 128; ++kk) { const int lc = r32 * 128 + 2 * kk + hi; const bf16x8 a = *(const LAS bf16x8*)(lds + ((lc ^ ((lc >> 7) & 15)) << 4)), bfr = *(const bf16x8*)(bp + (size_t)kk * 4096); acc = __builtin_amdgcn_mfma_f32_32x32x16_bf16(a, bfr, acc, 0, 0, 0); }
    float cb = 0.f;
#pragma unroll 8
    for (int ic = 0; ic < 32; ++ic) cb += cbp[(ic * 2 + kv) * 256 + 32 * wid + r32];
    LAS unsigned char* hidL = lds + 69632;
#pragma unroll
    for (int r = 0; r < 16; ++r) { const int n = (r & 3) + 8 * (r >> 2) + 4 * hi; *(LAS bf16*)(hidL + n * HID_PITCH + (32 * wid + r32) * 2) = (bf16)f2bf(gelu_tanh(acc[r] + cb)); }
    asm volatile("s_waitcnt lgkmcnt(0)\n\ts_barrier" ::: "memory");
    if (wid == 0) {
        f32x16 o0 = {}, o1 = {};
#pragma unroll 4
        for (int kk = 0; kk < 16; ++kk) { const bf16x8 hb = *(const LAS bf16x8*)(hidL + r32 * HID_PITCH + (16 * kk + 8 * hi) * 2);
            const bf16x8 a0 = *(const bf16x8*)(w2 + (size_t)r32 * 256 + 16 * kk + 8 * hi), a1 = *(const bf16x8*)(w2 + (size_t)(32 + r32) * 256 + 16 * kk + 8 * hi);
            o0 = __builtin_amdgcn_mfma_f32_32x32x16_bf16(a0, hb, o0, 0, 0, 0); o1 = __builtin_amdgcn_mfma_f32_32x32x16_bf16(a1, hb, o1, 0, 0, 0); }
        float rs = 1.f;
        if (!kv) { float ss = 0.f;
#pragma unroll
            for (int r = 0; r < 16; ++r) ss += o0[r] * o0[r] + o1[r] * o1[r];
            auto rr = __builtin_amdgcn_permlane32_swap(__float_as_uint(ss), __float_as_uint(ss), false, false); ss = __uint_as_float(rr[0]) + __uint_as_float(rr[1]);
            rs = rsqrtf(ss * (1.f / 64.f) + 1e-6f); }
        const int n = n0 + r32; bf16* dst = (kv ? vcmp : kcmp) + ((size_t)bg * 512 + n) * 64;
#pragma unroll
        for (int r = 0; r < 16; ++r) { const int d = (r & 3) + 8 * (r >> 2) + 4 * hi;
            float v0 = o0[r] * rs, v1 = o1[r] * rs; if (!kv) { v0 *= kncmp[d]; v1 *= kncmp[d + 32]; }
            if (n >= NCMP) { v0 = 0.f; v1 = 0.f; }
            dst[d] = (bf16)f2bf(v0); dst[d + 32] = (bf16)f2bf(v1); }
    }
    asm volatile("s_waitcnt lgkmcnt(0)\n\ts_barrier" ::: "memory");
}
}
__global__ void __launch_bounds__(NTHREADS, 2) mk_fwd(Args a) {
    extern __shared__ __attribute__((aligned(16))) unsigned char lds[];
    Frame F;
    F.lds = (LAS unsigned char*)lds;
    F.tid = threadIdx.x; F.lane = F.tid & 63; F.wave = __builtin_amdgcn_readfirstlane(F.tid >> 6);
    F.G = gridDim.x; { const int bx = blockIdx.x; F.vcu = (F.G % 8 == 0) ? (bx % 8) * (F.G / 8) + bx / 8 : bx; }
    cg::grid_group grid = cg::this_grid();
    volatile LAS unsigned* xst = (volatile LAS unsigned*)(F.lds + 147424);
    if (F.tid < 8) xst[F.tid] = 0u;
    __syncthreads();
    const XcdBarrier xbar = xcd_barrier_post((unsigned*)(a.ws + WS_CTL) + 4096, xst);
    unsigned char* ws = a.ws;
    const int lo = a.ph_lo, hi = a.ph_hi & 0xff; const int tflags = a.ph_hi >> 8; (void)tflags;
    const att::AttnPtrs P{(const bf16*)(ws + WS_QKV), (const float*)(ws + WS_KMP), (const float*)(ws + WS_GATES), (const bf16*)(ws + WS_KCMP), (const bf16*)(ws + WS_VCMP), a.in[2], (bf16*)(ws + WS_MIX),
                          (unsigned*)(ws + WS_SELG), (bf16*)(ws + WS_PARTO), (float*)(ws + WS_PARTL)};
#define IN(k) (lo <= (k) && (k) < hi)
#define SEAM(k) do { if (IN(k) && IN((k) + 1)) { if ((k) == 0) grid.sync(); else xcd_barrier(xbar); } } while (0)
    if (IN(0)) { phase_prologue_a(F, a); } SEAM(0);
    if (IN(1)) { phase_prologue_b(F, a); } SEAM(1);
    if (IN(2)) {
        pg8::Gemm g{(const pg8::bf16_t*)(ws + WS_H), (const pg8::bf16_t*)(ws + WS_WIN), TOK, NIN_PAD, DM}; pg8::StaticOrder S; S.init(TOK, NIN_PAD, F.G, (int)blockIdx.x);
        pg8::EpiInProj E{(pg8::bf16_t*)(ws + WS_QKV), (float*)(ws + WS_GATES), (float*)(ws + WS_KMP), a.in[7], a.in[8], a.in[9], a.in[11], a.in[12]};
        pg8::gemm_phase<pg8::EpiInProj, pg8::StaticOrder, true, true>(F.lds, g, S, E);
    } SEAM(2);
    if (IN(3)) {
        if (!(tflags & 1)) att::moba_gate_phase(P, F.vcu, F.G, F.tid);
        if (!(tflags & 2)) for (int unit = F.vcu; unit < 256; unit += F.G)
            cmpr::compress_unit(F.lds, unit, (const bf16*)(ws + WS_QKV), (const bf16*)(ws + WS_W1K), (const bf16*)(ws + WS_W1V), (const bf16*)(ws + WS_W2K), (const bf16*)(ws + WS_W2V),
                                (const float*)(ws + WS_CBP), a.in[10], (bf16*)(ws + WS_KCMP), (bf16*)(ws + WS_VCMP));
    } SEAM(3);
    if (IN(4)) {
#if HYBRID == 3
        att::attn_phase(F.lds, P, (unsigned*)(ws + WS_CTL) + 64, tflags);
#else
        att::attn_phase(F.lds, P, (unsigned*)(ws + WS_CTL) + 64, 0);
#endif
    } SEAM(4);
    if (IN(5)) { att::moba_merge_pass(P, F.vcu, F.G, F.tid); } SEAM(5);
    if (IN(6)) {
        pg8::Gemm g{(const pg8::bf16_t*)(ws + WS_MIX), (const pg8::bf16_t*)(ws + WS_WOUT), TOK, DM, DM}; pg8::StaticOrder S; S.init(TOK, DM, F.G, (int)blockIdx.x);
        pg8::EpiOutProj E{(pg8::bf16_t*)(ws + WS_Y), (const float*)(ws + WS_MOD) + 2 * DM};
        pg8::gemm_phase<pg8::EpiOutProj, pg8::StaticOrder, true, true>(F.lds, g, S, E);
    } SEAM(6);
    if (IN(7)) { phase_norm2(F, a); } SEAM(7);
    if (IN(8)) {
        pg8::Gemm g{(const pg8::bf16_t*)(ws + WS_H), (const pg8::bf16_t*)(ws + WS_WGU), TOK, 2 * FF, DM}; pg8::StaticOrder S; S.init(TOK, 2 * FF, F.G, (int)blockIdx.x);
        pg8::EpiGateUp E{(pg8::bf16_t*)(ws + WS_ACT)};
        pg8::gemm_phase<pg8::EpiGateUp, pg8::StaticOrder, true, true>(F.lds, g, S, E);
    } SEAM(8);
    if (IN(9)) {
        pg8::Gemm g{(const pg8::bf16_t*)(ws + WS_ACT), (const pg8::bf16_t*)(ws + WS_WDN), TOK, DM, FF}; pg8::StaticOrder S; S.init(TOK, DM, F.G, (int)blockIdx.x);
        pg8::EpiDown E{a.in[0], (const pg8::bf16_t*)(ws + WS_Y), a.out, (const float*)(ws + WS_MOD) + 5 * DM};
        pg8::gemm_phase<pg8::EpiDown, pg8::StaticOrder, true, true>(F.lds, g, S, E);
    }
#undef IN
#undef SEAM
}

static void launch_phases(const Args& base, int lo, int hi, int grid, hipStream_t stream, int flags = 0) {
    Args a = base; a.ph_lo = lo; a.ph_hi = hi | (flags << 8);
    if (hi - lo > 1) { void* args[] = {&a}; (void)hipLaunchCooperativeKernel((const void*)mk_fwd, dim3(grid), dim3(NTHREADS), args, LDS_BYTES, stream); }
    else hipLaunchKernelGGL(mk_fwd, dim3(grid), dim3(NTHREADS), LDS_BYTES, stream, a);
}
extern "C" void kernel_launch(void* const* d_in, const int* in_sizes, int n_in, void* d_out, int out_size, void* d_ws, size_t ws_size, hipStream_t stream) {
    static int grid = 0;
    if (grid == 0) {
        int dev = 0, cus = 0, per_cu = 0;
        if (n_in != 23 || ws_size < 480 * MiB || hipGetDevice(&dev) != hipSuccess || hipDeviceGetAttribute(&cus, hipDeviceAttributeMultiprocessorCount, dev) != hipSuccess) { grid = -1; return; }
        if (hipFuncSetAttribute((const void*)mk_fwd, hipFuncAttributeMaxDynamicSharedMemorySize, LDS_BYTES) != hipSuccess) { grid = -1; return; }
        if (hipOccupancyMaxActiveBlocksPerMultiprocessor(&per_cu, (const void*)mk_fwd, NTHREADS, LDS_BYTES) != hipSuccess || per_cu < 1) { grid = -1; return; }
        grid = cus;
    }
    if (grid < 0) return;
    (void)hipMemsetAsync((char*)d_ws + WS_CTL, 0, CTL_ZERO_BYTES, stream);
    Args a{};
    for (int i = 0; i < 23; ++i) a.in[i] = (const float*)d_in[i];
    a.out = (float*)d_out; a.ws = (unsigned char*)d_ws;
    unsigned char* ws = (unsigned char*)d_ws;
#if HYBRID == 1
    launch_phases(a, 0, 1, grid, stream); launch_phases(a, 1, 2, grid, stream); launch_phases(a, 2, 3, grid, stream);
    const bf16* qkv = (const bf16*)(ws + WS_QKV); bf16* mix = (bf16*)(ws + WS_MIX); bf16* kcmp = (bf16*)(ws + WS_KCMP); bf16* vcmp = (bf16*)(ws + WS_VCMP);
    int* sel = (int*)(ws + 344 * MiB); float* obuf = (float*)(ws + 348 * MiB); const float* gates = (const float*)(ws + WS_GATES);
    nq::k_compress<<<dim3(4 * 2 * 512, 2), 256, 0, stream>>>(qkv, a.in[13], a.in[14], a.in[15], a.in[16], a.in[17], a.in[18], a.in[10], kcmp, vcmp);
    nq::k_moba<<<4 * 8 * SEQ / 4, 256, 0, stream>>>(qkv, (const float*)(ws + WS_KMP), a.in[2], mix);
    nq::k_nsa_cmp<<<4 * 2 * SEQ, 256, 0, stream>>>(qkv, kcmp, vcmp, gates, obuf, sel);
    nq::k_nsa_sel<<<4 * 2 * SEQ, 256, 0, stream>>>(qkv, sel, a.in[2], gates, obuf);
    nq::k_nsa_win<<<4 * 2 * SEQ, 256, 0, stream>>>(qkv, a.in[2], gates, obuf, mix);
    launch_phases(a, 5, 6, grid, stream); launch_phases(a, 6, 7, grid, stream); launch_phases(a, 7, 8, grid, stream); launch_phases(a, 8, 9, grid, stream);
#elif HYBRID == 2
    launch_phases(a, 0, 1, grid, stream); launch_phases(a, 1, 2, grid, stream); launch_phases(a, 2, 3, grid, stream);
    nq::k_compress<<<dim3(4 * 2 * 512, 2), 256, 0, stream>>>((const bf16*)(ws + WS_QKV), a.in[13], a.in[14], a.in[15], a.in[16], a.in[17], a.in[18], a.in[10], (bf16*)(ws + WS_KCMP), (bf16*)(ws + WS_VCMP));
    launch_phases(a, 4, 5, grid, stream);
    launch_phases(a, 5, 6, grid, stream); launch_phases(a, 6, 7, grid, stream); launch_phases(a, 7, 8, grid, stream); launch_phases(a, 8, 9, grid, stream);
#elif HYBRID == 3
    for (int p = 0; p < N_PHASES; ++p) {
#if defined(TIME_PHASE)
        if (p == TIME_PHASE) { for (int r = 0; r < TIME_REPS; ++r) { launch_phases(a, p, p + 1, grid, stream, TIME_FLAGS); (void)hipMemsetAsync((char*)d_ws + WS_CTL, 0, CTL_ZERO_BYTES, stream); } }
#endif
        launch_phases(a, p, p + 1, grid, stream);
#if defined(ABL_REPS)
        if (p == 3) { static bool once = false; if (!once) { once = true; (void)hipFuncSetAttribute((const void*)k_attn_abl, hipFuncAttributeMaxDynamicSharedMemorySize, LDS_BYTES); }
            for (int r = 0; r < ABL_REPS; ++r) { (void)hipMemsetAsync((char*)d_ws + WS_CTL + 512, 0, 4, stream); hipLaunchKernelGGL(k_attn_abl, dim3(grid), dim3(NTHREADS), LDS_BYTES, stream, a); } }
#endif
    }
#else
    launch_phases(a, 0, N_PHASES, grid, stream);
#endif
}
```

Measured before the change: 1.503 ms.

## Fuse MoBA merge into attention queue, fold residual into out-proj, overlap gate with compress

Several unrelated changes land together. The MoBA merge pass becomes work items inside the attention work queue, with done counters, so one grid barrier goes away. The residual add moves into the out-projection epilogue, which writes a bf16 x1 that the down-projection epilogue then reads. QK-norm gains are staged in LDS with the query scale pre-folded, and the SiLU exp scaling is folded into the gate/up weight transpose. Other edits: DPP reductions replace shuffles, nontemporal loads are added, the MoBA gate runs as a side task inside compress units, the LUT build is hoisted, and WGM changes from 8 to 6. Risks include a residual stream stored at bf16 precision and more intricate queue ordering.

```diff
diff --git a/kernel.hip b/kernel.hip
--- a/kernel.hip
+++ b/kernel.hip
@@ -10,7 +10,7 @@
 typedef short bf16x8 __attribute__((ext_vector_type(8)));
 typedef float f32x4 __attribute__((ext_vector_type(4)));
 typedef unsigned u32x4 __attribute__((ext_vector_type(4)));
-constexpr int BM = 256, BK = 64, HALF = 128, HTB = HALF * BK * 2  , STAGE_BYTES = 8 * HTB, NXCD = 8, WGM = 8;
+constexpr int BM = 256, BK = 64, HALF = 128, HTB = HALF * BK * 2  , STAGE_BYTES = 8 * HTB, NXCD = 8, WGM = 6;
 
 __host__ __device__ __forceinline__ int lds_byte(int r, int c) { const int st = (r >> 4) * 2 + (c >> 5), rr = r & 15, cc = c & 31, ob = rr * 64 + cc * 2; return st * 1024 + (ob ^ (((ob >> 9) & 1) << 5)); }
 __host__ __device__ __forceinline__ void stage_rc(int b, int& R, int& C) { const int st = b / 1024, sb = b % 1024, swz = sb ^ (((sb >> 9) & 1) << 5); R = (st >> 1) * 16 + swz / 64; C = (st & 1) * 32 + (swz % 64) / 2; }
@@ -166,7 +166,7 @@
     bf16_t* qkv;
     float* gates;
     float* kmean_part;
-    const float *qna, *kna, *qnb, *knsel, *knwin;
+    const __attribute__((address_space(3))) float* gl;
     __device__ __forceinline__ void operator()(const f32x4 (&acc)[2][2][4][2], const Unit& u, int wr, int wc, int fr, int fq) const {
         const int slot = u.pn * 4 + wc;
         if (slot > 44) return;
@@ -183,15 +183,16 @@
             }
             return;
         }
-        const float* gain = nullptr; float qscale = 1.f; bool is_ka = false; bf16_t* dst;
+        int gi = -1; bool is_ka = false; bf16_t* dst;
         constexpr size_t BIG = (size_t)4 * 8 * TOK_S * 64, SMALL = (size_t)4 * 2 * TOK_S * 64;
         if (slot < 32) { const int kind = slot >> 3, head = slot & 7; dst = qkv + kind * BIG + ((size_t)(b * 8 + head) * TOK_S) * 64;
-            if (kind == 0) { gain = qna; qscale = C2; } else if (kind == 1) { gain = kna; is_ka = true; } else if (kind == 3) { gain = qnb; qscale = C2; } }
+            if (kind == 0) gi = 0; else if (kind == 1) { gi = 1; is_ka = true; } else if (kind == 3) gi = 2; }
         else { const int kind = (slot - 32) >> 1, g = slot & 1; dst = qkv + 4 * BIG + kind * SMALL + ((size_t)(b * 2 + g) * TOK_S) * 64;
-            if (kind == 2) gain = knsel; else if (kind == 4) gain = knwin; }
+            if (kind == 2) gi = 3; else if (kind == 4) gi = 4; }
         float gv[16];
 #pragma unroll
-        for (int i = 0; i < 16; ++i) gv[i] = gain ? gain[(i >> 3) * 32 + 8 * fq + (i & 7)] * qscale : 1.f;
+        for (int i = 0; i < 16; ++i) gv[i] = gi >= 0 ? gl[gi * 64 + (i >> 3) * 32 + 8 * fq + (i & 7)] : 1.f;
+        const bool gain = gi >= 0;
         float cs[16];
 #pragma unroll
         for (int i = 0; i < 16; ++i) cs[i] = 0.f;
@@ -224,7 +225,9 @@
             }
         if (is_ka) {
 #pragma unroll
-            for (int i = 0; i < 16; ++i) { float s = cs[i]; s += __shfl_xor(s, 1); s += __shfl_xor(s, 2); s += __shfl_xor(s, 4); s += __shfl_xor(s, 8); cs[i] = s; }
+            for (int i = 0; i < 16; ++i) { float s = cs[i];
+                s += __builtin_bit_cast(float, __builtin_amdgcn_update_dpp(0, __builtin_bit_cast(int, s), 0xB1, 0xF, 0xF, true)); s += __builtin_bit_cast(float, __builtin_amdgcn_update_dpp(0, __builtin_bit_cast(int, s), 0x4E, 0xF, 0xF, true));
+                s += __builtin_bit_cast(float, __builtin_amdgcn_update_dpp(0, __builtin_bit_cast(int, s), 0x141, 0xF, 0xF, true)); s += __builtin_bit_cast(float, __builtin_amdgcn_update_dpp(0, __builtin_bit_cast(int, s), 0x140, 0xF, 0xF, true)); cs[i] = s; }
             if (fr == 0) { float* kp = kmean_part + ((size_t)((b * 8 + (slot & 7)) * 32 + blk) * 2 + wr) * 64 + 8 * fq;
                 *(f32x4*)kp = (f32x4){cs[0], cs[1], cs[2], cs[3]}; *(f32x4*)(kp + 4) = (f32x4){cs[4], cs[5], cs[6], cs[7]};
                 *(f32x4*)(kp + 32) = (f32x4){cs[8], cs[9], cs[10], cs[11]}; *(f32x4*)(kp + 36) = (f32x4){cs[12], cs[13], cs[14], cs[15]}; }
@@ -233,20 +236,24 @@
 };
 struct EpiOutProj {
     static constexpr bool PERM = true, AFTER_DRAIN = false;
-    bf16_t* y; const float* gt;
+    const float* x; bf16_t* x1; const float* gt;
     __device__ __forceinline__ void operator()(const f32x4 (&acc)[2][2][4][2], const Unit& u, int wr, int wc, int fr, int fq) const {
         const int b = u.pm >> 5; const int col0 = u.pn * BM + wc * 32 + 8 * fq; const float* gtb = gt + (size_t)b * 6144;
 #pragma unroll
         for (int bj = 0; bj < 2; ++bj) { const int c = col0 + bj * HALF; const f32x4 g40 = *(const f32x4*)(gtb + c), g41 = *(const f32x4*)(gtb + c + 4);
 #pragma unroll
-            for (int ai = 0; ai < 2; ++ai)
+            for (int ai = 0; ai < 2; ++ai) {
+                f32x4 x0[4], x1v[4];
+#pragma unroll
+                for (int m = 0; m < 4; ++m) { const size_t off = (size_t)(u.pm * BM + ai * HALF + wr * 64 + m * 16 + fr) * 1024 + c; x0[m] = __builtin_nontemporal_load((const f32x4*)(x + off)); x1v[m] = __builtin_nontemporal_load((const f32x4*)(x + off + 4)); }
 #pragma unroll
                 for (int m = 0; m < 4; ++m) { const size_t off = (size_t)(u.pm * BM + ai * HALF + wr * 64 + m * 16 + fr) * 1024 + c;
-                    const f32x4 y0 = g40 * acc[ai][bj][m][0], y1 = g41 * acc[ai][bj][m][1];
+                    const f32x4 y0 = x0[m] + g40 * acc[ai][bj][m][0], y1 = x1v[m] + g41 * acc[ai][bj][m][1];
                     u32x4 w; w.x = cvt_pk_bf16(y0[0], y0[1]); w.y = cvt_pk_bf16(y0[2], y0[3]); w.z = cvt_pk_bf16(y1[0], y1[1]); w.w = cvt_pk_bf16(y1[2], y1[3]);
-                    *(u32x4*)(y + off) = w; } }
+                    *(u32x4*)(x1 + off) = w; } } }
     }
 };
+__device__ __forceinline__ float gated(float g, float u) { return (g * u) * __builtin_amdgcn_rcpf(1.f + __builtin_amdgcn_exp2f(g)); }
 struct EpiGateUp {
     static constexpr bool PERM = true, AFTER_DRAIN = false;
     bf16_t* act;
@@ -258,26 +265,26 @@
             for (int m = 0; m < 4; ++m) { const size_t row = (size_t)(u.pm * BM + ai * HALF + wr * 64 + m * 16 + fr);
                 const f32x4 g0 = acc[ai][0][m][0], g1 = acc[ai][0][m][1], u0 = acc[ai][1][m][0], u1 = acc[ai][1][m][1];
                 u32x4 w;
-                w.x = cvt_pk_bf16(silu_fast(g0[0]) * u0[0], silu_fast(g0[1]) * u0[1]); w.y = cvt_pk_bf16(silu_fast(g0[2]) * u0[2], silu_fast(g0[3]) * u0[3]);
-                w.z = cvt_pk_bf16(silu_fast(g1[0]) * u1[0], silu_fast(g1[1]) * u1[1]); w.w = cvt_pk_bf16(silu_fast(g1[2]) * u1[2], silu_fast(g1[3]) * u1[3]);
+                w.x = cvt_pk_bf16(gated(g0[0], u0[0]), gated(g0[1], u0[1])); w.y = cvt_pk_bf16(gated(g0[2], u0[2]), gated(g0[3], u0[3]));
+                w.z = cvt_pk_bf16(gated(g1[0], u1[0]), gated(g1[1], u1[1])); w.w = cvt_pk_bf16(gated(g1[2], u1[2]), gated(g1[3], u1[3]));
                 *(u32x4*)(act + row * 2816 + h0) = w; }
     }
 };
 struct EpiDown {
     static constexpr bool PERM = true, AFTER_DRAIN = false;
-    const float* x; const bf16_t* y; float* out; const float* gt;
+    const bf16_t* x1; float* out; const float* gt;
     __device__ __forceinline__ void operator()(const f32x4 (&acc)[2][2][4][2], const Unit& u, int wr, int wc, int fr, int fq) const {
         const int b = u.pm >> 5; const int col0 = u.pn * BM + wc * 32 + 8 * fq; const float* gtb = gt + (size_t)b * 6144;
 #pragma unroll
         for (int bj = 0; bj < 2; ++bj) { const int c = col0 + bj * HALF; const f32x4 g40 = *(const f32x4*)(gtb + c), g41 = *(const f32x4*)(gtb + c + 4);
-#pragma unroll
-            for (int ai = 0; ai < 2; ++ai)
-#pragma unroll
-                for (int m = 0; m < 4; ++m) { const size_t off = (size_t)(u.pm * BM + ai * HALF + wr * 64 + m * 16 + fr) * 1024 + c;
-                    const f32x4 x0 = *(const f32x4*)(x + off), x1 = *(const f32x4*)(x + off + 4); const u32x4 yw = *(const u32x4*)(y + off);
-                    const f32x4 y0 = {__builtin_bit_cast(float, yw.x << 16), __builtin_bit_cast(float, yw.x & 0xffff0000u), __builtin_bit_cast(float, yw.y << 16), __builtin_bit_cast(float, yw.y & 0xffff0000u)};
-                    const f32x4 y1 = {__builtin_bit_cast(float, yw.z << 16), __builtin_bit_cast(float, yw.z & 0xffff0000u), __builtin_bit_cast(float, yw.w << 16), __builtin_bit_cast(float, yw.w & 0xffff0000u)};
-                    *(f32x4*)(out + off) = (x0 + y0) + g40 * acc[ai][bj][m][0]; *(f32x4*)(out + off + 4) = (x1 + y1) + g41 * acc[ai][bj][m][1]; } }
+            u32x4 xw[8];
+#pragma unroll
+            for (int i = 0; i < 8; ++i) xw[i] = __builtin_nontemporal_load((const u32x4*)(x1 + (size_t)(u.pm * BM + (i >> 2) * HALF + wr * 64 + (i & 3) * 16 + fr) * 1024 + c));
+#pragma unroll
+            for (int i = 0; i < 8; ++i) { const int ai = i >> 2, m = i & 3; const size_t off = (size_t)(u.pm * BM + ai * HALF + wr * 64 + m * 16 + fr) * 1024 + c;
+                const f32x4 y0 = {__builtin_bit_cast(float, xw[i].x << 16), __builtin_bit_cast(float, xw[i].x & 0xffff0000u), __builtin_bit_cast(float, xw[i].y << 16), __builtin_bit_cast(float, xw[i].y & 0xffff0000u)};
+                const f32x4 y1 = {__builtin_bit_cast(float, xw[i].z << 16), __builtin_bit_cast(float, xw[i].z & 0xffff0000u), __builtin_bit_cast(float, xw[i].w << 16), __builtin_bit_cast(float, xw[i].w & 0xffff0000u)};
+                *(f32x4*)(out + off) = y0 + g40 * acc[ai][bj][m][0]; *(f32x4*)(out + off + 4) = y1 + g41 * acc[ai][bj][m][1]; } }
     }
 };
 }
@@ -289,8 +296,6 @@
 constexpr size_t WS_MOD = 2 * MiB;
 constexpr size_t WS_CBP = 2 * MiB + 512 * 1024;
 constexpr size_t WS_KMP = 3 * MiB;
-constexpr size_t WS_BIAS2 = 4 * MiB;
-constexpr size_t WS_SSP = 449 * MiB;
 constexpr size_t WS_WIN = 6 * MiB, WS_WOUT = 12 * MiB, WS_WGU = 14 * MiB, WS_WDN = 25 * MiB;
 constexpr size_t WS_W1K = 31 * MiB, WS_W1V = 32 * MiB, WS_W2K = 33 * MiB, WS_W2V = 33 * MiB + 64 * 1024;
 constexpr size_t WS_KCMP = 34 * MiB, WS_VCMP = 35 * MiB;
@@ -326,21 +331,23 @@
 struct Args { const float* in[23]; float* out; unsigned char* ws; int ph_lo, ph_hi; };
 struct Frame { LAS unsigned char* lds; int tid, lane, wave, vcu, G; };
 
-struct MapId { __device__ __forceinline__ size_t off(int n, int k, int K) const { return (size_t)n * K + k; } };
-struct MapWin { __device__ __forceinline__ size_t off(int n, int k, int K) const { const int s = n >> 6, d = n & 63; return (size_t)(256 * (s >> 2) + 128 * (d >> 5) + 32 * (s & 3) + (d & 31)) * K + k; } };
-struct MapWgu { __device__ __forceinline__ size_t off(int n, int k, int K) const { const int up = n >= FF, hdn = up ? n - FF : n; return (size_t)(256 * (hdn >> 7) + 128 * up + (hdn & 127)) * K + k; } };
-struct MapFrag { __device__ __forceinline__ size_t off(int n, int k, int K) const { return ((size_t)((k >> 4) * 8 + (n >> 5)) * 64 + ((k >> 3) & 1) * 32 + (n & 31)) * 8 + (k & 7); } };
+struct MapId { __device__ __forceinline__ size_t off(int n, int k, int K) const { return (size_t)n * K + k; } __device__ __forceinline__ float scale(int) const { return 1.f; } };
+struct MapWin { __device__ __forceinline__ size_t off(int n, int k, int K) const { const int s = n >> 6, d = n & 63; return (size_t)(256 * (s >> 2) + 128 * (d >> 5) + 32 * (s & 3) + (d & 31)) * K + k; } __device__ __forceinline__ float scale(int) const { return 1.f; } };
+struct MapWgu { __device__ __forceinline__ size_t off(int n, int k, int K) const { const int up = n >= FF, hdn = up ? n - FF : n; return (size_t)(256 * (hdn >> 7) + 128 * up + (hdn & 127)) * K + k; }
+    __device__ __forceinline__ float scale(int n0) const { return n0 >= FF ? -0.6931471805599453f : -1.4426950408889634f; } };
+struct MapFrag { __device__ __forceinline__ size_t off(int n, int k, int K) const { return ((size_t)((k >> 4) * 8 + (n >> 5)) * 64 + ((k >> 3) & 1) * 32 + (n & 31)) * 8 + (k & 7); } __device__ __forceinline__ float scale(int) const { return 1.f; } };
 __device__ __forceinline__ void transpose_load(const float* __restrict__ W, int N, int item, int lane, f32x4 (&v)[16]) {
     const int nblk = (N + 63) / 64, kb = item / nblk, nb = item % nblk, k0 = 64 * kb, n0 = 64 * nb;
     const int nc = n0 + 4 * (lane & 15); const bool nin = nc < N;
 #pragma unroll
-    for (int i = 0; i < 16; ++i) { const int kk = 4 * i + (lane >> 4); v[i] = nin ? *(const GAS f32x4*)(W + (size_t)(k0 + kk) * N + nc) : (f32x4){0.f, 0.f, 0.f, 0.f}; }
+    for (int i = 0; i < 16; ++i) { const int kk = 4 * i + (lane >> 4); v[i] = nin ? __builtin_nontemporal_load((const GAS f32x4*)(W + (size_t)(k0 + kk) * N + nc)) : (f32x4){0.f, 0.f, 0.f, 0.f}; }
 }
 template <class Map>
 __device__ __forceinline__ void transpose_store(const f32x4 (&v)[16], int K, int N, bf16* WT, LAS float* scr, int item, int lane, const Map& map) {
     const int nblk = (N + 63) / 64, kb = item / nblk, nb = item % nblk, k0 = 64 * kb, n0 = 64 * nb;
-#pragma unroll
-    for (int i = 0; i < 16; ++i) { const int kk = 4 * i + (lane >> 4); LAS float* d = scr + (4 * (lane & 15)) * 68 + kk; d[0] = v[i][0]; d[68] = v[i][1]; d[136] = v[i][2]; d[204] = v[i][3]; }
+    const float sc = map.scale(n0);
+#pragma unroll
+    for (int i = 0; i < 16; ++i) { const int kk = 4 * i + (lane >> 4); LAS float* d = scr + (4 * (lane & 15)) * 68 + kk; d[0] = v[i][0] * sc; d[68] = v[i][1] * sc; d[136] = v[i][2] * sc; d[204] = v[i][3] * sc; }
     LDS_WAIT(); asm volatile("" ::: "memory");
     const int c = lane & 7;
 #pragma unroll
@@ -387,7 +394,7 @@
         for (int i = 0; i < 8; ++i) { const int idx = F.lane + 64 * i, bb = idx >> 7, kk = idx & 127; scr[kk * 4 + bb] = silu_acc(c[bb * DM + ks * 128 + kk]); }
         LDS_WAIT(); asm volatile("" ::: "memory");
 #pragma unroll 32
-        for (int k = 0; k < 128; ++k) { const float w = w_ada[(size_t)(ks * 128 + k) * 6144 + n]; const f32x4 sv = *(const LAS f32x4*)(scr + 4 * k);
+        for (int k = 0; k < 128; ++k) { const float w = __builtin_nontemporal_load(w_ada + (size_t)(ks * 128 + k) * 6144 + n); const f32x4 sv = *(const LAS f32x4*)(scr + 4 * k);
             acc0 += sv[0] * w; acc1 += sv[1] * w; acc2 += sv[2] * w; acc3 += sv[3] * w; }
         LDS_WAIT(); asm volatile("" ::: "memory");
         float* o = modp + (size_t)ks * 4 * 6144 + n; o[0] = acc0; o[6144] = acc1; o[2 * 6144] = acc2; o[3 * 6144] = acc3; }
@@ -398,30 +405,32 @@
         for (int i = ic * 64; i < ic * 64 + 64; ++i) acc += pe[i] * w1[(size_t)i * 256 + n];
         cbp[(ic * 2 + kv) * 256 + n] = acc; }
 }
-template <bool ADDY>
-__device__ __forceinline__ void norm_load4(Frame& F, int row0, const float* in, const bf16* yin, f32x4 (&v)[4][4], unsigned long long (&yw)[4][4]) {
-#pragma unroll
-    for (int r = 0; r < 4; ++r) { const int row = row0 + r; const GAS f32x4* xr = (const GAS f32x4*)(in + (size_t)row * DM) + F.lane;
-#pragma unroll
-        for (int j = 0; j < 4; ++j) v[r][j] = xr[64 * j];
-        if (ADDY) { const GAS unsigned long long* yr = (const GAS unsigned long long*)(yin + (size_t)row * DM) + F.lane;
-#pragma unroll
-            for (int j = 0; j < 4; ++j) yw[r][j] = yr[64 * j]; } }
-}
-template <bool ADDY>
-__device__ __forceinline__ void norm_rows(Frame& F, int blk, const float* in, const bf16* yin, const f32x4 (&gs)[4], const f32x4 (&sh)[4], bf16* out) {
+template <bool BF>
+__device__ __forceinline__ void norm_load4(Frame& F, int row0, const void* in, f32x4 (&v)[4][4], unsigned long long (&yw)[4][4]) {
+#pragma unroll
+    for (int r = 0; r < 4; ++r) { const int row = row0 + r;
+        if (!BF) { const GAS f32x4* xr = (const GAS f32x4*)((const float*)in + (size_t)row * DM) + F.lane;
+#pragma unroll
+            for (int j = 0; j < 4; ++j) v[r][j] = __builtin_nontemporal_load(xr + 64 * j); }
+        else { const GAS unsigned long long* yr = (const GAS unsigned long long*)((const bf16*)in + (size_t)row * DM) + F.lane;
+#pragma unroll
+            for (int j = 0; j < 4; ++j) yw[r][j] = __builtin_nontemporal_load(yr + 64 * j); } }
+}
+template <bool BF>
+__device__ __forceinline__ void norm_rows(Frame& F, int blk, const void* in, const f32x4 (&gs)[4], const f32x4 (&sh)[4], bf16* out) {
     const int rowb = blk * 128 + F.wave * 16;
     f32x4 vn[4][4]; unsigned long long yn[4][4];
-    norm_load4<ADDY>(F, rowb, in, yin, vn, yn);
+    norm_load4<BF>(F, rowb, in, vn, yn);
     for (int i0 = 0; i0 < 16; i0 += 4) {
         f32x4 v[4][4]; float ss[4];
 #pragma unroll
         for (int r = 0; r < 4; ++r)
 #pragma unroll
-            for (int j = 0; j < 4; ++j) { v[r][j] = vn[r][j];
-                if (ADDY) { const unsigned lo = (unsigned)yn[r][j], hi = (unsigned)(yn[r][j] >> 32);
-                    v[r][j] += (f32x4){__builtin_bit_cast(float, lo << 16), __builtin_bit_cast(float, lo & 0xffff0000u), __builtin_bit_cast(float, hi << 16), __builtin_bit_cast(float, hi & 0xffff0000u)}; } }
-        if (i0 + 4 < 16) norm_load4<ADDY>(F, rowb + i0 + 4, in, yin, vn, yn);
+            for (int j = 0; j < 4; ++j) {
+                if (!BF) v[r][j] = vn[r][j];
+                else { const unsigned lo = (unsigned)yn[r][j], hi = (unsigned)(yn[r][j] >> 32);
+                    v[r][j] = (f32x4){__builtin_bit_cast(float, lo << 16), __builtin_bit_cast(float, lo & 0xffff0000u), __builtin_bit_cast(float, hi << 16), __builtin_bit_cast(float, hi & 0xffff0000u)}; } }
+        if (i0 + 4 < 16) norm_load4<BF>(F, rowb + i0 + 4, in, vn, yn);
 #pragma unroll
         for (int r = 0; r < 4; ++r) { float s = 0.f;
 #pragma unroll
@@ -454,7 +463,7 @@
         for (int ks = 0; ks < 8; ++ks) { s0 += *(const f32x4*)(modp + ((size_t)ks * 4 + b) * 6144 + c0); s1 += *(const f32x4*)(modp + ((size_t)ks * 4 + b) * 6144 + DM + c0); }
         s0 += *(const f32x4*)(b_ada + c0); s1 += *(const f32x4*)(b_ada + DM + c0);
         sh[j] = s0; gs[j] = *(const f32x4*)(g + c0) * (s1 + 1.0f); }
-    norm_rows<false>(F, blk, a.in[0], nullptr, gs, sh, (bf16*)(ws + WS_H)); }
+    norm_rows<false>(F, blk, a.in[0], gs, sh, (bf16*)(ws + WS_H)); }
 }
 __device__ __forceinline__ void phase_norm2(Frame& F, const Args& a) {
     unsigned char* ws = a.ws; const float* g = a.in[20];
@@ -462,29 +471,9 @@
         f32x4 gs[4], sh[4];
 #pragma unroll
         for (int j = 0; j < 4; ++j) { const int c0 = 4 * F.lane + 256 * j; sh[j] = *(const f32x4*)(mod + 3 * DM + c0); gs[j] = *(const f32x4*)(g + c0) * (*(const f32x4*)(mod + 4 * DM + c0) + 1.0f); }
-        norm_rows<true>(F, blk, a.in[0], (const bf16*)(ws + WS_Y), gs, sh, (bf16*)(ws + WS_H)); }
-}
-
-__device__ __forceinline__ void phase_bias2(Frame& F, const Args& a) {
-    unsigned char* ws = a.ws; const float* mod = (const float*)(ws + WS_MOD); const bf16* wt = (const bf16*)(ws + WS_WGU); float* bias2 = (float*)(ws + WS_BIAS2);
-    const int gw = F.vcu * NWAVES + F.wave, NGW = F.G * NWAVES;
-    f32x4 sh[4][4];
-#pragma unroll
-    for (int bb = 0; bb < 4; ++bb)
-#pragma unroll
-        for (int j = 0; j < 4; ++j) sh[bb][j] = *(const f32x4*)(mod + (size_t)bb * 6144 + 3 * DM + 16 * F.lane + 4 * j);
-    for (int c = gw; c < 2 * FF; c += NGW) {
-        const v4u w0 = *(const GAS v4u*)(wt + (size_t)c * DM + 16 * F.lane), w1 = *(const GAS v4u*)(wt + (size_t)c * DM + 16 * F.lane + 8);
-        const unsigned wu[8] = {w0.x, w0.y, w0.z, w0.w, w1.x, w1.y, w1.z, w1.w};
-        float s[4] = {0.f, 0.f, 0.f, 0.f};
-#pragma unroll
-        for (int j = 0; j < 4; ++j) { const float e0 = __builtin_bit_cast(float, wu[2 * j] << 16), e1 = __builtin_bit_cast(float, wu[2 * j] & 0xffff0000u), e2 = __builtin_bit_cast(float, wu[2 * j + 1] << 16), e3 = __builtin_bit_cast(float, wu[2 * j + 1] & 0xffff0000u);
-#pragma unroll
-            for (int bb = 0; bb < 4; ++bb) s[bb] += (sh[bb][j][0] * e0 + sh[bb][j][1] * e1) + (sh[bb][j][2] * e2 + sh[bb][j][3] * e3); }
-#pragma unroll
-        for (int bb = 0; bb < 4; ++bb) { const float t = wave_sum(s[bb]); if (F.lane == 0) bias2[(size_t)bb * 2 * FF + c] = t; }
-    }
-}
+        norm_rows<true>(F, blk, ws + WS_Y, gs, sh, (bf16*)(ws + WS_H)); }
+}
+
 #define XB_TMO      128
 #define XB_XCNT(j)  (256  + 64 * (j))
 #define XB_XSUB(j)  (1280 + 64 * (j))
@@ -539,14 +528,13 @@
             asm volatile("s_waitcnt vmcnt(0)" ::: "memory");
             const unsigned og = xb_add(&bar[XB_TOP], 1u);
             const unsigned tg = og / nx;
-            if (og + 1u == (tg + 1u) * nx) xb_add(&bar[XB_TOPGEN], 1u);
-            else XB_SPIN(xb_ld(&bar[XB_TOPGEN]) == tg, bar);
             __builtin_amdgcn_fence(__ATOMIC_ACQUIRE, "agent");
+            if (og + 1u != (tg + 1u) * nx) XB_SPIN(xb_ld(&bar[XB_TOP]) < (tg + 1u) * nx, bar);
             xb_add(&bar[XB_XGEN(b.x)], 1u);
             asm volatile("s_waitcnt vmcnt(0)" ::: "memory");
         } else {
+            __builtin_amdgcn_fence(__ATOMIC_ACQUIRE, "agent");
             XB_SPIN(xb_ld(&bar[XB_XGEN(b.x)]) == gen, bar);
-            __builtin_amdgcn_fence(__ATOMIC_ACQUIRE, "agent");
             asm volatile("s_waitcnt vmcnt(0)" ::: "memory");
         }
     }
@@ -740,8 +728,7 @@
     const int lane = fresh_lane(), r32 = lane & 31, hi = lane >> 5;
 #pragma unroll
     for (int r = 0; r < 16; ++r) { const int orow = (r & 3) + 8 * (r >> 2) + 4 * hi;
-#pragma unroll
-        for (int d0 = 0; d0 < 2; ++d0) stg[orow * 64 + d0 * 32 + r32] = (bf16)f2bf(o[d0][r]); }
+        { const unsigned pk_ = cvtpk(o[0][r], o[1][r]); stg[orow * 64 + r32] = (bf16)pk_; stg[orow * 64 + 32 + r32] = (bf16)(pk_ >> 16); } }
     asm volatile("s_waitcnt lgkmcnt(0)" ::: "memory");
 #pragma unroll
     for (int i = 0; i < 4; ++i) { const int row = i * 8 + (lane >> 3), ch = lane & 7; const u32x4 v = *(const LAS u32x4*)(stg + row * 64 + ch * 8); *(u32x4*)(dst + rowoff(row) + ch * 8) = v; }
@@ -797,7 +784,26 @@
             const unsigned m = moba_gate32(kmf, i, qr[k], hi);
             if (hi == 0) P.selg[(size_t)bh * SEQ + qpos] = m; } }
 }
-__device__ __forceinline__ void moba_past_item(const Ctx& c, const AttnPtrs& P, int b, int h, int j, int flags = 0) {
+__device__ __forceinline__ void moba_merge_range(const AttnPtrs& P, int tok0, int tok1, int tid);
+__device__ __forceinline__ void st_wt(bf16* p, u32x4 v) { asm volatile("global_store_dwordx4 %0, %1, off sc0 sc1\n\ts_nop 0" :: "v"(p), "v"(v) : "memory"); }
+__device__ __forceinline__ void st_wt(float* p, float v) { asm volatile("global_store_dword %0, %1, off sc0 sc1" :: "v"(p), "v"(v) : "memory"); }
+__device__ __forceinline__ u32x4 ld_wt(const void* p) { u32x4 r; asm volatile("global_load_dwordx4 %0, %1, off sc0 sc1" : "=v"(r) : "v"(p) : "memory"); return r; }
+__device__ __forceinline__ void moba_gate_tasks_w17(const AttnPtrs& P, int vcu, int tid) {
+    const int lane = tid & 63, r32 = lane & 31, hi = lane >> 5; const int wid = __builtin_amdgcn_readfirstlane(tid >> 6);
+    const int bh = vcu >> 3;
+    bf16x8 kmf[4]; moba_kmean_frags(P, bh, r32, hi, kmf);
+    const bf16* QA = P.qkv + ((size_t)bh * SEQ) * 64;
+    bf16x8 qr[5][4];
+#pragma unroll
+    for (int k = 0; k < 5; ++k) { const int t = wid - 1 + 7 * k; if (t < 32) { const int idx = (vcu & 7) * 32 + t, i = idx >> 3, w = idx & 7; const int qpos = 256 * i + 32 * w + r32;
+#pragma unroll
+        for (int d0 = 0; d0 < 4; ++d0) qr[k][d0] = *(const bf16x8*)(QA + (size_t)qpos * 64 + d0 * 16 + hi * 8); } }
+#pragma unroll
+    for (int k = 0; k < 5; ++k) { const int t = wid - 1 + 7 * k; if (t < 32) { const int idx = (vcu & 7) * 32 + t, i = idx >> 3, w = idx & 7; const int qpos = 256 * i + 32 * w + r32;
+        const unsigned m = moba_gate32(kmf, i, qr[k], hi);
+        if (hi == 0) P.selg[(size_t)bh * SEQ + qpos] = m; } }
+}
+__device__ __forceinline__ void moba_past_item(const Ctx& c, const AttnPtrs& P, int b, int h, int j, unsigned* done, int flags = 0) {
     const int bh = b * 8 + h, tid = threadIdx.x;
     const bf16* QA = P.qkv + ((size_t)bh * SEQ) * 64; const bf16* KA = QA + QKV_BIG + (size_t)256 * j * 64; const bf16* VA = QA + 2 * QKV_BIG + (size_t)256 * j * 64;
     const LAS float* lut = (const LAS float*)(c.lds + LDS_LUTG) + h * LUT_PITCH;
@@ -810,22 +816,27 @@
     const unsigned* sg = P.selg + (size_t)bh * SEQ;
     if (tid < 256) list[tid] = (unsigned short)((256 * j + tid) | (3 << 13));
     int total = 256;
-    for (int base = (j + 1) * 256; base < SEQ; base += 2048) {
-        const int q0 = base + 4 * tid; uint4 m4 = make_uint4(0u, 0u, 0u, 0u); if (q0 < SEQ) m4 = *(const uint4*)(sg + q0);
-        const unsigned long long b0 = __ballot((m4.x >> j) & 1u), b1 = __ballot((m4.y >> j) & 1u), b2 = __ballot((m4.z >> j) & 1u), b3 = __ballot((m4.w >> j) & 1u);
-        const int c0 = (int)__popcll(b0), c1 = (int)__popcll(b1), c2 = (int)__popcll(b2), c3 = (int)__popcll(b3);
-        if ((tid & 63) == 0) wcnt[c.wid] = (unsigned)(c0 + c1 + c2 + c3);
+    {
+        const int base0 = (j + 1) * 256;
+        uint4 m4s[4]; unsigned long long bl[4][4];
+#pragma unroll
+        for (int p = 0; p < 4; ++p) { const int q0 = base0 + 2048 * p + 4 * tid; m4s[p] = make_uint4(0u, 0u, 0u, 0u); if (q0 < SEQ) m4s[p] = *(const uint4*)(sg + q0); }
+#pragma unroll
+        for (int p = 0; p < 4; ++p) { bl[p][0] = __ballot((m4s[p].x >> j) & 1u); bl[p][1] = __ballot((m4s[p].y >> j) & 1u); bl[p][2] = __ballot((m4s[p].z >> j) & 1u); bl[p][3] = __ballot((m4s[p].w >> j) & 1u);
+            if ((tid & 63) == 0) wcnt[p * 8 + c.wid] = (unsigned)(__popcll(bl[p][0]) + __popcll(bl[p][1]) + __popcll(bl[p][2]) + __popcll(bl[p][3])); }
         asm volatile("s_waitcnt vmcnt(0) lgkmcnt(0)\n\ts_barrier" ::: "memory");
-        int off = total, tot = 0;
-#pragma unroll
-        for (int w = 0; w < 8; ++w) { const int v = (int)wcnt[w]; off += (w < c.wid) ? v : 0; tot += v; }
         const unsigned long long below = (1ull << (tid & 63)) - 1ull; const unsigned lowj = (1u << j) - 1u;
-        if ((m4.x >> j) & 1u) list[off + __popcll(b0 & below)] = (unsigned short)((q0 + 0) | (__popc(m4.x & lowj) << 13)); off += c0;
-        if ((m4.y >> j) & 1u) list[off + __popcll(b1 & below)] = (unsigned short)((q0 + 1) | (__popc(m4.y & lowj) << 13)); off += c1;
-        if ((m4.z >> j) & 1u) list[off + __popcll(b2 & below)] = (unsigned short)((q0 + 2) | (__popc(m4.z & lowj) << 13)); off += c2;
-        if ((m4.w >> j) & 1u) list[off + __popcll(b3 & below)] = (unsigned short)((q0 + 3) | (__popc(m4.w & lowj) << 13));
-        total += tot;
-        asm volatile("s_waitcnt lgkmcnt(0)\n\ts_barrier" ::: "memory");
+#pragma unroll
+        for (int p = 0; p < 4; ++p) { const int q0 = base0 + 2048 * p + 4 * tid;
+            int off = total, tot = 0;
+#pragma unroll
+            for (int w = 0; w < 8; ++w) { const int v = (int)wcnt[p * 8 + w]; off += (w < c.wid) ? v : 0; tot += v; }
+            const uint4 m4 = m4s[p];
+            if ((m4.x >> j) & 1u) list[off + __popcll(bl[p][0] & below)] = (unsigned short)((q0 + 0) | (__popc(m4.x & lowj) << 13)); off += (int)__popcll(bl[p][0]);
+            if ((m4.y >> j) & 1u) list[off + __popcll(bl[p][1] & below)] = (unsigned short)((q0 + 1) | (__popc(m4.y & lowj) << 13)); off += (int)__popcll(bl[p][1]);
+            if ((m4.z >> j) & 1u) list[off + __popcll(bl[p][2] & below)] = (unsigned short)((q0 + 2) | (__popc(m4.z & lowj) << 13)); off += (int)__popcll(bl[p][2]);
+            if ((m4.w >> j) & 1u) list[off + __popcll(bl[p][3] & below)] = (unsigned short)((q0 + 3) | (__popc(m4.w & lowj) << 13));
+            total += tot; }
     }
     total = __builtin_amdgcn_readfirstlane(total);
     { const int npad = (32 - (total & 31)) & 31; if (tid < npad) list[total + tid] = 0xFFFFu; }
@@ -855,43 +866,54 @@
             l_reg += rowsum32(s0, s1);
             pv_tile<false>(o, vp0 + tt * SLOT, s0, s1, 0u); }
         const float L = pair_sum(l_reg);
-        if (hi == 0 && valid) P.part_l[((size_t)bh * SEQ + q) * 4 + (e >> 13)] = L;
+        if (hi == 0 && valid) st_wt(P.part_l + ((size_t)bh * SEQ + q) * 4 + (e >> 13), L);
         LAS bf16* stg = (LAS bf16*)(c.lds + LDS_OST) + c.wid * 2048;
 #pragma unroll
         for (int r = 0; r < 16; ++r) { const int orow = (r & 3) + 8 * (r >> 2) + 4 * hi;
-#pragma unroll
-            for (int d0 = 0; d0 < 2; ++d0) stg[orow * 64 + d0 * 32 + r32] = (bf16)f2bf(o[d0][r]); }
+            { const unsigned pk_ = cvtpk(o[0][r], o[1][r]); stg[orow * 64 + r32] = (bf16)pk_; stg[orow * 64 + 32 + r32] = (bf16)(pk_ >> 16); } }
         asm volatile("s_waitcnt lgkmcnt(0)" ::: "memory");
 #pragma unroll
         for (int it = 0; it < 4; ++it) { const int row = it * 8 + (lane >> 3), chn = lane & 7; const unsigned e2 = list[32 * ch + row];
             const u32x4 v = *(const LAS u32x4*)(stg + row * 64 + chn * 8);
-            if (e2 != 0xFFFFu) *(u32x4*)(P.part_o + (((size_t)bh * SEQ + (e2 & 0x1FFFu)) * 4 + (e2 >> 13)) * 64 + chn * 8) = v; }
+            if (e2 != 0xFFFFu) st_wt(P.part_o + (((size_t)bh * SEQ + (e2 & 0x1FFFu)) * 4 + (e2 >> 13)) * 64 + chn * 8, v); }
         asm volatile("s_waitcnt lgkmcnt(0)" ::: "memory");
     }
+    asm volatile("s_waitcnt vmcnt(0) lgkmcnt(0)\n\ts_barrier" ::: "memory");
+    if (tid == 0) (void)__hip_atomic_fetch_add(done, 1u, __ATOMIC_RELAXED, __HIP_MEMORY_SCOPE_AGENT);
+}
+__device__ __forceinline__ void moba_merge_item(const Ctx& c, const AttnPtrs& P, int m, unsigned* done) {
+    if (threadIdx.x == 0) { unsigned sp = 0; while (__hip_atomic_load(done, __ATOMIC_RELAXED, __HIP_MEMORY_SCOPE_AGENT) < 1024u && ++sp < (1u << 22)) __builtin_amdgcn_s_sleep(2); }
+    asm volatile("s_waitcnt vmcnt(0) lgkmcnt(0)\n\ts_barrier" ::: "memory");
+    moba_merge_range(P, 128 * m, 128 * m + 128, threadIdx.x);
     asm volatile("s_waitcnt lgkmcnt(0)\n\ts_barrier" ::: "memory");
 }
-__device__ __forceinline__ void moba_merge_pass(const AttnPtrs& P, int vcu, int G, int tid) {
+__device__ __forceinline__ void moba_merge_range(const AttnPtrs& P, int tok0, int tok1, int tid) {
     const int lane = tid & 63, h = lane >> 3, chn = lane & 7; const int wid = __builtin_amdgcn_readfirstlane(tid >> 6);
-#pragma unroll 2
-    for (int tok = vcu * 8 + wid; tok < TOK; tok += G * 8) { const int b = tok >> 13, q = tok & (SEQ - 1);
-        const size_t qi = (size_t)(b * 8 + h) * SEQ + q;
-        const unsigned sg = P.selg[qi]; const f32x4 l4 = *(const f32x4*)(P.part_l + qi * 4);
-        u32x4 pv[4];
-#pragma unroll
-        for (int sidx = 0; sidx < 4; ++sidx) pv[sidx] = *(const u32x4*)(P.part_o + (qi * 4 + sidx) * 64 + chn * 8);
-        const int ns = __popc(sg);
-        float Lt = l4[3];
-        f32x4 a0 = {__uint_as_float(pv[3].x << 16), __uint_as_float(pv[3].x & 0xffff0000u), __uint_as_float(pv[3].y << 16), __uint_as_float(pv[3].y & 0xffff0000u)};
-        f32x4 a1 = {__uint_as_float(pv[3].z << 16), __uint_as_float(pv[3].z & 0xffff0000u), __uint_as_float(pv[3].w << 16), __uint_as_float(pv[3].w & 0xffff0000u)};
-#pragma unroll
-        for (int sidx = 0; sidx < 3; ++sidx) { const bool on = sidx < ns; const u32x4 w = pv[sidx];
-            const unsigned wx = on ? w.x : 0u, wy = on ? w.y : 0u, wz = on ? w.z : 0u, ww = on ? w.w : 0u;
-            Lt += on ? l4[sidx] : 0.f;
-            a0 += (f32x4){__uint_as_float(wx << 16), __uint_as_float(wx & 0xffff0000u), __uint_as_float(wy << 16), __uint_as_float(wy & 0xffff0000u)};
-            a1 += (f32x4){__uint_as_float(wz << 16), __uint_as_float(wz & 0xffff0000u), __uint_as_float(ww << 16), __uint_as_float(ww & 0xffff0000u)}; }
-        const float inv = 1.f / Lt; a0 *= inv; a1 *= inv;
-        const u32x4 w = {cvtpk(a0[0], a0[1]), cvtpk(a0[2], a0[3]), cvtpk(a1[0], a1[1]), cvtpk(a1[2], a1[3])};
-        *(u32x4*)(P.mix + (size_t)tok * DM + h * 64 + chn * 8) = w; }
+    for (int tb = tok0 + wid; tb < tok1; tb += 32) {
+        u32x4 pv[4][4], lw[4]; unsigned sg[4];
+#pragma unroll
+        for (int t = 0; t < 4; ++t) { const int tok = tb + 8 * t; const int b = tok >> 13, q = tok & (SEQ - 1); const size_t qi = (size_t)(b * 8 + h) * SEQ + q;
+            sg[t] = P.selg[qi]; lw[t] = ld_wt(P.part_l + qi * 4);
+#pragma unroll
+            for (int sidx = 0; sidx < 4; ++sidx) pv[t][sidx] = ld_wt(P.part_o + (qi * 4 + sidx) * 64 + chn * 8); }
+        asm volatile("s_waitcnt vmcnt(0)" : "+v"(lw[0]), "+v"(lw[1]), "+v"(lw[2]), "+v"(lw[3]),
+                     "+v"(pv[0][0]), "+v"(pv[0][1]), "+v"(pv[0][2]), "+v"(pv[0][3]), "+v"(pv[1][0]), "+v"(pv[1][1]), "+v"(pv[1][2]), "+v"(pv[1][3]),
+                     "+v"(pv[2][0]), "+v"(pv[2][1]), "+v"(pv[2][2]), "+v"(pv[2][3]), "+v"(pv[3][0]), "+v"(pv[3][1]), "+v"(pv[3][2]), "+v"(pv[3][3]) :: "memory");
+#pragma unroll
+        for (int t = 0; t < 4; ++t) { const int tok = tb + 8 * t; const int ns = __popc(sg[t]);
+            float Lt = __uint_as_float(lw[t].w);
+            f32x4 a0 = {__uint_as_float(pv[t][3].x << 16), __uint_as_float(pv[t][3].x & 0xffff0000u), __uint_as_float(pv[t][3].y << 16), __uint_as_float(pv[t][3].y & 0xffff0000u)};
+            f32x4 a1 = {__uint_as_float(pv[t][3].z << 16), __uint_as_float(pv[t][3].z & 0xffff0000u), __uint_as_float(pv[t][3].w << 16), __uint_as_float(pv[t][3].w & 0xffff0000u)};
+#pragma unroll
+            for (int sidx = 0; sidx < 3; ++sidx) { const bool on = sidx < ns; const u32x4 w = pv[t][sidx];
+                const unsigned wx = on ? w.x : 0u, wy = on ? w.y : 0u, wz = on ? w.z : 0u, ww = on ? w.w : 0u;
+                Lt += on ? __uint_as_float(sidx == 0 ? lw[t].x : sidx == 1 ? lw[t].y : lw[t].z) : 0.f;
+                a0 += (f32x4){__uint_as_float(wx << 16), __uint_as_float(wx & 0xffff0000u), __uint_as_float(wy << 16), __uint_as_float(wy & 0xffff0000u)};
+                a1 += (f32x4){__uint_as_float(wz << 16), __uint_as_float(wz & 0xffff0000u), __uint_as_float(ww << 16), __uint_as_float(ww & 0xffff0000u)}; }
+            const float inv = 1.f / Lt; a0 *= inv; a1 *= inv;
+            const u32x4 w = {cvtpk(a0[0], a0[1]), cvtpk(a0[2], a0[3]), cvtpk(a1[0], a1[1]), cvtpk(a1[2], a1[3])};
+            *(u32x4*)(P.mix + (size_t)tok * DM + h * 64 + chn * 8) = w; }
+    }
 }
 
 __device__ __forceinline__ void nsa_item(const Ctx& c, const AttnPtrs& P, int b, int g, int ci, int flags = 0) {
@@ -902,7 +924,7 @@
     const bf16* KC = P.kcmp + (size_t)(b * 2 + g) * 512 * 64; const bf16* VC = P.vcmp + (size_t)(b * 2 + g) * 512 * 64;
     bf16x8 qr[4];
 #pragma unroll
-    for (int d0 = 0; d0 < 4; ++d0) qr[d0] = *(const bf16x8*)(QB + (size_t)qpos * 64 + d0 * 16 + c.hi * 8);
+    for (int d0 = 0; d0 < 4; ++d0) qr[d0] = __builtin_nontemporal_load((const bf16x8*)(QB + (size_t)qpos * 64 + d0 * 16 + c.hi * 8));
     asm volatile("" : "+v"(qr[0]), "+v"(qr[1]), "+v"(qr[2]), "+v"(qr[3]));
     const LAS float* lut = (const LAS float*)(c.lds + LDS_LUTG) + (8 + hb) * LUT_PITCH;
     LAS float* imp = (LAS float*)(c.lds + LDS_IMP);
@@ -937,17 +959,17 @@
 #pragma unroll
                     for (int a = 0; a < 4; ++a) iv[a] = g4[a] + x[a]; }
                 else { iv[0] = g4[0] + carry; iv[1] = g4[1] + x[0]; iv[2] = g4[2] + x[1]; iv[3] = g4[3] + x[2]; carry = x[3]; }
-#pragma unroll
-                for (int a = 0; a < 4; ++a) impt[jb + 2 * a + c.hi] = (bf16)f2bf(iv[a]);
+                { const unsigned p01 = cvtpk(iv[0], iv[1]), p23 = cvtpk(iv[2], iv[3]);
+                  impt[jb + c.hi] = (bf16)p01; impt[jb + 2 + c.hi] = (bf16)(p01 >> 16); impt[jb + 4 + c.hi] = (bf16)p23; impt[jb + 6 + c.hi] = (bf16)(p23 >> 16); }
             }
             pv_tile<false>(o, vp, s0, s1, 0u);
         });
     }
     const float Lc = pair_sum(l_reg); const float invLc = Lc > 0.f ? 1.f / Lc : 0.f;
     { LAS float* wsfw = (LAS float*)(c.lds + LDS_WSF) + c.wid * 64; if (c.hi == 0) wsfw[32 + c.r32] = invLc; }
-    const float* gp = P.gates + ((size_t)b * SEQ + qpos) * 24 + hb * 3; float g0 = gp[0], g1 = gp[1], g2 = gp[2];
+    const float* gp = P.gates + ((size_t)b * SEQ + qpos) * 24 + hb * 3; float g0 = __builtin_nontemporal_load(gp), g1 = __builtin_nontemporal_load(gp + 1), g2 = __builtin_nontemporal_load(gp + 2);
     {
-        asm volatile("s_waitcnt lgkmcnt(0)\n\ts_barrier" ::: "memory");
+        asm volatile("s_waitcnt lgkmcnt(0)" ::: "memory");
         const int fl = fresh_lane(); const int qq = 8 * c.wid + (fl >> 3), cc = fl & 7;
         unsigned m0 = 0u, m1 = 0u, m2w = 0u, m3 = 0u;
         if (ci <= 15 || (flags & 16)) { m0 = (ci >= 31) ? 0xffffffffu : ((2u << ci) - 1u); }
@@ -964,8 +986,7 @@
                 unsigned m = v[0];
 #pragma unroll
                 for (int k = 1; k < 16; ++k) m = max(m, v[k]);
-#pragma unroll
-                for (int sft = 1; sft < 8; sft <<= 1) m = max(m, (unsigned)__shfl_xor((int)m, sft));
+                m = max(m, (unsigned)__builtin_amdgcn_update_dpp(0, (int)m, 0xB1, 0xF, 0xF, true)); m = max(m, (unsigned)__builtin_amdgcn_update_dpp(0, (int)m, 0x4E, 0xF, 0xF, true)); m = max(m, (unsigned)__builtin_amdgcn_update_dpp(0, (int)m, 0x141, 0xF, 0xF, true));
                 if (m != 0u) { const int jb = 127 - (int)(m & 127u); const unsigned bit = 1u << (jb & 31); const int wsel = jb >> 5;
                     m0 |= (wsel == 0) ? bit : 0u; m1 |= (wsel == 1) ? bit : 0u; m2w |= (wsel == 2) ? bit : 0u; m3 |= (wsel == 3) ? bit : 0u;
 #pragma unroll
@@ -1035,24 +1056,29 @@
     asm volatile("s_waitcnt lgkmcnt(0)\n\ts_barrier" ::: "memory");
 }
 
-__device__ __forceinline__ void attn_phase(LAS unsigned char* lds, const AttnPtrs& P, unsigned* qcounter, int flags) {
+__device__ __forceinline__ void attn_build_luts(LAS unsigned char* lds, const float* rel_bias) {
+    LAS float* lutg = (LAS float*)((LAS char*)lds + LDS_LUTG);
+    for (int idx = threadIdx.x; idx < 16 * 115; idx += NTHREADS) { const int hh = idx / 115, d = idx % 115;
+        lutg[hh * LUT_PITCH + d] = (d == 0) ? -INFINITY : (rel_bias[t5_bucket(d - 1) * 16 + hh] - rel_bias[31 * 16 + hh]) * LOG2E; }
+    asm volatile("s_waitcnt vmcnt(0) lgkmcnt(0)\n\ts_barrier" ::: "memory");
+}
+__device__ __forceinline__ void attn_phase(LAS unsigned char* lds, const AttnPtrs& P, unsigned* qcounter, int flags, bool luts_ready = false) {
     Ctx c = make_ctx(lds, threadIdx.x);
     LAS unsigned* misc = (LAS unsigned*)(c.lds + LDS_MISC);
-    { LAS float* lutg = (LAS float*)(c.lds + LDS_LUTG);
-      for (int idx = threadIdx.x; idx < 16 * 115; idx += NTHREADS) { const int hh = idx / 115, d = idx % 115;
-          lutg[hh * LUT_PITCH + d] = (d == 0) ? -INFINITY : (P.rel_bias[t5_bucket(d - 1) * 16 + hh] - P.rel_bias[31 * 16 + hh]) * LOG2E; }
-      asm volatile("s_waitcnt vmcnt(0) lgkmcnt(0)\n\ts_barrier" ::: "memory"); }
+    if (!luts_ready) attn_build_luts(lds, P.rel_bias);
+    unsigned* done = qcounter + 16;
     for (;;) {
         if (threadIdx.x == 0) misc[0] = __hip_atomic_fetch_add(qcounter, 1u, __ATOMIC_RELAXED, __HIP_MEMORY_SCOPE_AGENT);
         asm volatile("s_waitcnt vmcnt(0) lgkmcnt(0)\n\ts_barrier" ::: "memory");
         const unsigned k = misc[0];
         asm volatile("s_waitcnt lgkmcnt(0)\n\ts_barrier" ::: "memory");
-        if (k >= 2048u) break;
-        const bool is_mp = k >= 512u && k < 1536u;
-        if (flags & (is_mp ? 2 : 1)) continue;
-        if (k < 512u) { const int s_ = 127 - (int)(k >> 3), bg = k & 7; nsa_item(c, P, bg >> 1, bg & 1, s_, flags); }
-        else if (k < 1536u) { const int kk = (int)k - 512, j = kk >> 5, bh = kk & 31; moba_past_item(c, P, bh >> 3, bh & 7, j, flags); }
-        else { const int kk = (int)k - 1536; const int s_ = 63 - (kk >> 3), bg = kk & 7; nsa_item(c, P, bg >> 1, bg & 1, s_, flags); }
+        if (k >= 2304u) break;
+        int nsa = -1;
+        if (k < 1536u) { const int t3 = (int)k / 3, r3 = (int)k - 3 * t3;
+            if (r3 == 0) nsa = t3; else { const int kk = 2 * t3 + r3 - 1, j = kk >> 5, bh = kk & 31; moba_past_item(c, P, bh >> 3, bh & 7, j, done, flags); } }
+        else if (k < 1792u) nsa = (int)k - 1024;
+        else { const int idx = (int)k - 1792; if (idx & 1) moba_merge_item(c, P, idx >> 1, done); else nsa = 768 + (idx >> 1); }
+        if (nsa >= 0) { const int s_ = 127 - (nsa >> 3), bg = nsa & 7; nsa_item(c, P, bg >> 1, bg & 1, s_, flags); }
     }
 }
 #undef MFMA32
@@ -1063,14 +1089,15 @@
 using f32x16 = __attribute__((ext_vector_type(16))) float;
 constexpr int HID_PITCH = 528;
 __device__ __forceinline__ float gelu_tanh(float v) { const float u = fminf(fmaxf(0.7978845608028654f * (v + 0.044715f * v * v * v), -15.f), 15.f); const float e = __expf(2.f * u); return 0.5f * v * (1.f + (e - 1.f) / (e + 1.f)); }
-__device__ __forceinline__ void compress_unit(LAS unsigned char* lds, int unit, const bf16* qkv, const bf16* w1k, const bf16* w1v, const bf16* w2k, const bf16* w2v, const float* cbp, const float* kncmp, bf16* kcmp, bf16* vcmp) {
+template <class Side>
+__device__ __forceinline__ void compress_unit(Side&& side, LAS unsigned char* lds, int unit, const bf16* qkv, const bf16* w1k, const bf16* w1v, const bf16* w2k, const bf16* w2v, const float* cbp, const float* kncmp, bf16* kcmp, bf16* vcmp) {
     const int tid = threadIdx.x, lane = tid & 63, r32 = lane & 31, hi = lane >> 5; const int wid = __builtin_amdgcn_readfirstlane(tid >> 6);
     const int kv = unit & 1, u = (unit >> 1) & 15, bg = unit >> 5;
     const bf16* src = qkv + 4 * QKV_BIG + (kv ? QKV_SMALL : 0) + (size_t)bg * SEQ * 64;
     const bf16* w1 = kv ? w1v : w1k; const bf16* w2 = kv ? w2v : w2k;
     const int n0 = 32 * u;
     { const bf16* sp = src + (size_t)16 * n0 * 64;
-      for (int ch = tid; ch < 4224; ch += NTHREADS) { v4u v = {0u, 0u, 0u, 0u}; if (16 * n0 + (ch >> 3) < SEQ) v = *(const GAS v4u*)(sp + (size_t)ch * 8);
+      for (int ch = tid; ch < 4224; ch += NTHREADS) { v4u v = {0u, 0u, 0u, 0u}; if (16 * n0 + (ch >> 3) < SEQ) v = __builtin_nontemporal_load((const GAS v4u*)(sp + (size_t)ch * 8));
           *(LAS v4u*)(lds + ((ch ^ ((ch >> 7) & 15)) << 4)) = v; } }
     asm volatile("s_waitcnt vmcnt(0) lgkmcnt(0)\n\ts_barrier" ::: "memory");
     const bf16* bp = w1 + ((size_t)wid * 64 + lane) * 8;
@@ -1102,7 +1129,7 @@
             float v0 = o0[r] * rs, v1 = o1[r] * rs; if (!kv) { v0 *= kncmp[d]; v1 *= kncmp[d + 32]; }
             if (n >= NCMP) { v0 = 0.f; v1 = 0.f; }
             dst[d] = (bf16)f2bf(v0); dst[d + 32] = (bf16)f2bf(v1); }
-    }
+    } else side();
     asm volatile("s_waitcnt lgkmcnt(0)\n\ts_barrier" ::: "memory");
 }
 }
@@ -1112,7 +1139,6 @@
     F.lds = (LAS unsigned char*)lds;
     F.tid = threadIdx.x; F.lane = F.tid & 63; F.wave = __builtin_amdgcn_readfirstlane(F.tid >> 6);
     F.G = gridDim.x; { const int bx = blockIdx.x; F.vcu = (F.G % 8 == 0) ? (bx % 8) * (F.G / 8) + bx / 8 : bx; }
-    cg::grid_group grid = cg::this_grid();
     volatile LAS unsigned* xst = (volatile LAS unsigned*)(F.lds + 147424);
     if (F.tid < 8) xst[F.tid] = 0u;
     __syncthreads();
@@ -1122,31 +1148,40 @@
     const att::AttnPtrs P{(const bf16*)(ws + WS_QKV), (const float*)(ws + WS_KMP), (const float*)(ws + WS_GATES), (const bf16*)(ws + WS_KCMP), (const bf16*)(ws + WS_VCMP), a.in[2], (bf16*)(ws + WS_MIX),
                           (unsigned*)(ws + WS_SELG), (bf16*)(ws + WS_PARTO), (float*)(ws + WS_PARTL)};
 #define IN(k) (lo <= (k) && (k) < hi)
-#define SEAM(k) do { if (IN(k) && IN((k) + 1)) { if ((k) == 0) grid.sync(); else xcd_barrier(xbar); } } while (0)
+#define SEAM(k) do { if (IN(k) && IN((k) + 1)) xcd_barrier(xbar); } while (0)
     if (IN(0)) { phase_prologue_a(F, a); } SEAM(0);
     if (IN(1)) { phase_prologue_b(F, a); } SEAM(1);
     if (IN(2)) {
         pg8::Gemm g{(const pg8::bf16_t*)(ws + WS_H), (const pg8::bf16_t*)(ws + WS_WIN), TOK, NIN_PAD, DM}; pg8::StaticOrder S; S.init(TOK, NIN_PAD, F.G, (int)blockIdx.x);
-        pg8::EpiInProj E{(pg8::bf16_t*)(ws + WS_QKV), (float*)(ws + WS_GATES), (float*)(ws + WS_KMP), a.in[7], a.in[8], a.in[9], a.in[11], a.in[12]};
+        LAS float* gl = (LAS float*)(F.lds + RING_BYTES);
+        if (F.tid < 320) { const int k = F.tid >> 6, d = F.tid & 63; const float* src = k == 0 ? a.in[7] : k == 1 ? a.in[8] : k == 2 ? a.in[9] : k == 3 ? a.in[11] : a.in[12];
+            gl[F.tid] = src[d] * ((k == 0 || k == 2) ? pg8::C2 : 1.f); }
+        __syncthreads();
+        pg8::EpiInProj E{(pg8::bf16_t*)(ws + WS_QKV), (float*)(ws + WS_GATES), (float*)(ws + WS_KMP), gl};
         pg8::gemm_phase<pg8::EpiInProj, pg8::StaticOrder, true, true>(F.lds, g, S, E);
     } SEAM(2);
     if (IN(3)) {
-        if (!(tflags & 1)) att::moba_gate_phase(P, F.vcu, F.G, F.tid);
-        if (!(tflags & 2)) for (int unit = F.vcu; unit < 256; unit += F.G)
-            cmpr::compress_unit(F.lds, unit, (const bf16*)(ws + WS_QKV), (const bf16*)(ws + WS_W1K), (const bf16*)(ws + WS_W1V), (const bf16*)(ws + WS_W2K), (const bf16*)(ws + WS_W2V),
+        if (F.G == 256 && !tflags) {
+            cmpr::compress_unit([&]() { att::moba_gate_tasks_w17(P, F.vcu, F.tid); }, F.lds, F.vcu, (const bf16*)(ws + WS_QKV), (const bf16*)(ws + WS_W1K), (const bf16*)(ws + WS_W1V), (const bf16*)(ws + WS_W2K), (const bf16*)(ws + WS_W2V),
                                 (const float*)(ws + WS_CBP), a.in[10], (bf16*)(ws + WS_KCMP), (bf16*)(ws + WS_VCMP));
+        } else {
+            if (!(tflags & 1)) att::moba_gate_phase(P, F.vcu, F.G, F.tid);
+            if (!(tflags & 2)) for (int unit = F.vcu; unit < 256; unit += F.G)
+                cmpr::compress_unit([]() {}, F.lds, unit, (const bf16*)(ws + WS_QKV), (const bf16*)(ws + WS_W1K), (const bf16*)(ws + WS_W1V), (const bf16*)(ws + WS_W2K), (const bf16*)(ws + WS_W2V),
+                                    (const float*)(ws + WS_CBP), a.in[10], (bf16*)(ws + WS_KCMP), (bf16*)(ws + WS_VCMP));
+        }
+        if (IN(4)) att::attn_build_luts(F.lds, a.in[2]);
     } SEAM(3);
     if (IN(4)) {
 #if HYBRID == 3
         att::attn_phase(F.lds, P, (unsigned*)(ws + WS_CTL) + 64, tflags);
 #else
-        att::attn_phase(F.lds, P, (unsigned*)(ws + WS_CTL) + 64, 0);
+        att::attn_phase(F.lds, P, (unsigned*)(ws + WS_CTL) + 64, 0, IN(3));
 #endif
-    } SEAM(4);
-    if (IN(5)) { att::moba_merge_pass(P, F.vcu, F.G, F.tid); } SEAM(5);
+    } if (IN(4) && IN(6)) xcd_barrier(xbar);
     if (IN(6)) {
         pg8::Gemm g{(const pg8::bf16_t*)(ws + WS_MIX), (const pg8::bf16_t*)(ws + WS_WOUT), TOK, DM, DM}; pg8::StaticOrder S; S.init(TOK, DM, F.G, (int)blockIdx.x);
-        pg8::EpiOutProj E{(pg8::bf16_t*)(ws + WS_Y), (const float*)(ws + WS_MOD) + 2 * DM};
+        pg8::EpiOutProj E{a.in[0], (pg8::bf16_t*)(ws + WS_Y), (const float*)(ws + WS_MOD) + 2 * DM};
         pg8::gemm_phase<pg8::EpiOutProj, pg8::StaticOrder, true, true>(F.lds, g, S, E);
     } SEAM(6);
     if (IN(7)) { phase_norm2(F, a); } SEAM(7);
@@ -1157,7 +1192,7 @@
     } SEAM(8);
     if (IN(9)) {
         pg8::Gemm g{(const pg8::bf16_t*)(ws + WS_ACT), (const pg8::bf16_t*)(ws + WS_WDN), TOK, DM, FF}; pg8::StaticOrder S; S.init(TOK, DM, F.G, (int)blockIdx.x);
-        pg8::EpiDown E{a.in[0], (const pg8::bf16_t*)(ws + WS_Y), a.out, (const float*)(ws + WS_MOD) + 5 * DM};
+        pg8::EpiDown E{(const pg8::bf16_t*)(ws + WS_Y), a.out, (const float*)(ws + WS_MOD) + 5 * DM};
         pg8::gemm_phase<pg8::EpiDown, pg8::StaticOrder, true, true>(F.lds, g, S, E);
     }
 #undef IN
```

Result: faster. 1.385 ms (-7.9%).
